# Optimization experiments

Hardware: AMD Instinct MI355X
Metric: run time of the kernel (lower is better)

Reference implementation:

```python
"""Hybrid parallel-head-group backbone for a flow-matching generator over latent tokens.

Two trunk layers; each layer = adaLN-modulated RMSNorm -> ONE combined input projection whose
columns are split among three parallel head groups (multi-head latent attention with a
decoupled 2-D axial rotary key, FNet-style 2-D Fourier mixing, short gated depthwise conv),
per-group RMSNorm, concatenation, ONE output projection, gated residual; then an adaLN-modulated
gated ConvFFN (depthwise width-3 conv on the gate branch). Context tokens form an un-noised
prefix processed by the same weights, modulated by c_ctx, reading only context tokens.

Inputs : x (BATCH, SEQ, D_MODEL), c (BATCH, D_MODEL), ctx (BATCH, CTX_LEN, D_MODEL), c_ctx (D_MODEL,)
         plus per-layer parameters stacked on a leading DEPTH axis.
Output : latent stream (BATCH, SEQ, D_MODEL).
"""
import jax, jax.numpy as jnp
from jax import lax

D_MODEL = 1024
BATCH = 8
SEQ = 2048
DEPTH = 2

CTX_LEN = 256
GRID_W = 64
MLA_HEADS = 4
QK_NOPE = 128
QK_ROPE = 64
V_DIM = 128
Q_LORA = 384
KV_LORA = 256
MLA_W = MLA_HEADS * V_DIM
FNET_GROUPS = 4
FNET_W = 256
CONV_W = 256
D_MIX = MLA_W + FNET_W + CONV_W
MLA_IN = Q_LORA + KV_LORA + QK_ROPE
D_IN = MLA_IN + FNET_W + 3 * CONV_W
D_FF = 2816
ROPE_THETA = 10000.0
Q_BLOCK = 128
EPS = 1e-6
SM_SCALE = (QK_NOPE + QK_ROPE) ** -0.5


def rmsnorm(x, g):
    xf = x.astype(jnp.float32)
    y = xf * lax.rsqrt(jnp.mean(xf * xf, axis=-1, keepdims=True) + EPS)
    return (y * g.astype(jnp.float32)).astype(x.dtype)


def modulate(h, shift, scale):
    return h * (1 + scale) + shift


def dwconv3(x, w, b):
    xp = jnp.pad(x, ((0, 0), (1, 1), (0, 0)))
    return xp[:, :-2] * w[0] + xp[:, 1:-1] * w[1] + xp[:, 2:] * w[2] + b


def axial_rope_tables(n_tokens):
    rows = n_tokens // GRID_W
    r = jnp.repeat(jnp.arange(rows), GRID_W).astype(jnp.float32)
    cidx = jnp.tile(jnp.arange(GRID_W), rows).astype(jnp.float32)
    half = QK_ROPE // 2
    inv = ROPE_THETA ** (-jnp.arange(0, half, 2, dtype=jnp.float32) / half)
    ang = jnp.stack([r[:, None] * inv, cidx[:, None] * inv], axis=1)
    return jnp.cos(ang), jnp.sin(ang)


def apply_axial_rope(x, cos, sin):
    shp = x.shape
    xf = x.astype(jnp.float32).reshape(shp[:-1] + (2, 2, QK_ROPE // 4))
    x1, x2 = xf[..., 0, :], xf[..., 1, :]
    out = jnp.stack([x1 * cos - x2 * sin, x1 * sin + x2 * cos], axis=-2)
    return out.reshape(shp).astype(x.dtype)


def mla_project(p, w_uq, q_norm_g, w_ukv, kv_norm_g, rope):
    cq = rmsnorm(p[..., :Q_LORA], q_norm_g)
    ckv = rmsnorm(p[..., Q_LORA:Q_LORA + KV_LORA], kv_norm_g)
    k_rope = p[..., Q_LORA + KV_LORA:]
    q = jnp.einsum('blr,rhd->blhd', cq, w_uq)
    kv = jnp.einsum('blr,rhd->blhd', ckv, w_ukv)
    q_nope, q_rope = q[..., :QK_NOPE], q[..., QK_NOPE:]
    k_nope, v = kv[..., :QK_NOPE], kv[..., QK_NOPE:]
    if rope is not None:
        cos, sin = rope
        q_rope = apply_axial_rope(q_rope, cos[:, None], sin[:, None])
        k_rope = apply_axial_rope(k_rope, cos, sin)
    return q_nope, q_rope, k_nope, k_rope, v


def mla_attend(q_n, q_r, k_n, k_r, v):
    s = (jnp.einsum('bqhd,bkhd->bhqk', q_n, k_n)
         + jnp.einsum('bqhr,bkr->bhqk', q_r, k_r)).astype(jnp.float32) * SM_SCALE
    p = jax.nn.softmax(s, axis=-1).astype(v.dtype)
    return jnp.einsum('bhqk,bkhd->bqhd', p, v)


def mla_attend_blocked(q_n, q_r, k_n, k_r, v):
    B, L, H, _ = q_n.shape
    nb = L // Q_BLOCK
    qn_b = jnp.moveaxis(q_n.reshape(B, nb, Q_BLOCK, H, QK_NOPE), 1, 0)
    qr_b = jnp.moveaxis(q_r.reshape(B, nb, Q_BLOCK, H, QK_ROPE), 1, 0)
    out = lax.map(lambda qs: mla_attend(qs[0], qs[1], k_n, k_r, v), (qn_b, qr_b))
    return jnp.moveaxis(out, 0, 1).reshape(B, L, H * V_DIM)


def fourier_mix(u):
    B, L, _ = u.shape
    ug = u.astype(jnp.float32).reshape(B, L, FNET_GROUPS, FNET_W // FNET_GROUPS)
    y = jnp.fft.fft2(ug, axes=(1, 3), norm='ortho').real
    return y.reshape(B, L, FNET_W).astype(u.dtype)


def short_gated_conv(p, w, b):
    bg, cg, xv = p[..., :CONV_W], p[..., CONV_W:2 * CONV_W], p[..., 2 * CONV_W:]
    return bg * dwconv3(cg * xv, w, b)


def merge_groups(att, p_rest, sconv_w, sconv_b, out_norm_g, w_out):
    y_f = fourier_mix(p_rest[..., :FNET_W])
    y_c = short_gated_conv(p_rest[..., FNET_W:], sconv_w, sconv_b)
    y = jnp.concatenate([rmsnorm(att, out_norm_g[:MLA_W]),
                         rmsnorm(y_f, out_norm_g[MLA_W:MLA_W + FNET_W]),
                         rmsnorm(y_c, out_norm_g[MLA_W + FNET_W:])], axis=-1)
    return y @ w_out


def conv_ffn(x, shift, scale, g, w_up, cw, cb, w_down):
    h = modulate(rmsnorm(x, g), shift, scale)
    u = h @ w_up
    gate = dwconv3(u[..., :D_FF], cw, cb)
    return (jax.nn.silu(gate) * u[..., D_FF:]) @ w_down


def setup_inputs(seed: int = 0) -> dict:
    key = jax.random.key(seed)
    ks = jax.random.split(key, 24)
    f32 = jnp.float32
    nrm = lambda k, shp, s: jax.random.normal(k, shp, f32) * s
    L = DEPTH
    return {
        "x": nrm(ks[0], (BATCH, SEQ, D_MODEL), 1.0),
        "c": nrm(ks[1], (BATCH, D_MODEL), 1.0),
        "ctx": nrm(ks[2], (BATCH, CTX_LEN, D_MODEL), 1.0),
        "c_ctx": nrm(ks[3], (D_MODEL,), 1.0),
        "ada_w": nrm(ks[4], (L, D_MODEL, 6 * D_MODEL), D_MODEL ** -0.5),
        "ada_b": nrm(ks[5], (L, 6 * D_MODEL), 0.02),
        "norm1_g": 1.0 + nrm(ks[6], (L, D_MODEL), 0.02),
        "w_in": nrm(ks[7], (L, D_MODEL, D_IN), D_MODEL ** -0.5),
        "q_norm_g": 1.0 + nrm(ks[8], (L, Q_LORA), 0.02),
        "kv_norm_g": 1.0 + nrm(ks[9], (L, KV_LORA), 0.02),
        "w_uq": nrm(ks[10], (L, Q_LORA, MLA_HEADS, QK_NOPE + QK_ROPE), Q_LORA ** -0.5),
        "w_ukv": nrm(ks[11], (L, KV_LORA, MLA_HEADS, QK_NOPE + V_DIM), KV_LORA ** -0.5),
        "sconv_w": nrm(ks[12], (L, 3, CONV_W), 3 ** -0.5),
        "sconv_b": nrm(ks[13], (L, CONV_W), 0.02),
        "out_norm_g": 1.0 + nrm(ks[14], (L, D_MIX), 0.02),
        "w_out": nrm(ks[15], (L, D_MIX, D_MODEL), D_MIX ** -0.5),
        "norm2_g": 1.0 + nrm(ks[16], (L, D_MODEL), 0.02),
        "w_up": nrm(ks[17], (L, D_MODEL, 2 * D_FF), D_MODEL ** -0.5),
        "ffconv_w": nrm(ks[18], (L, 3, D_FF), 3 ** -0.5),
        "ffconv_b": nrm(ks[19], (L, D_FF), 0.02),
        "w_down": nrm(ks[20], (L, D_FF, D_MODEL), D_FF ** -0.5),
        "final_g": 1.0 + nrm(ks[21], (D_MODEL,), 0.02),
    }


def reference(x, c, ctx, c_ctx, ada_w, ada_b, norm1_g, w_in, q_norm_g, kv_norm_g, w_uq, w_ukv,
              sconv_w, sconv_b, out_norm_g, w_out, norm2_g, w_up, ffconv_w, ffconv_b, w_down,
              final_g):
    B, S, _ = x.shape
    rope = axial_rope_tables(S)
    x_lat, x_ctx = x, ctx
    for l in range(DEPTH):
        last = l == DEPTH - 1
        mod_l = (jax.nn.silu(c) @ ada_w[l] + ada_b[l])[:, None, :]
        mod_c = (jax.nn.silu(c_ctx) @ ada_w[l] + ada_b[l])[None, None, :]
        sh1, sc1, ga1, sh2, sc2, ga2 = jnp.split(mod_l, 6, axis=-1)
        csh1, csc1, cga1, csh2, csc2, cga2 = jnp.split(mod_c, 6, axis=-1)

        p_lat = modulate(rmsnorm(x_lat, norm1_g[l]), sh1, sc1) @ w_in[l]
        p_ctx = modulate(rmsnorm(x_ctx, norm1_g[l]), csh1, csc1) @ w_in[l]
        ql_n, ql_r, kl_n, kl_r, vl = mla_project(p_lat[..., :MLA_IN], w_uq[l], q_norm_g[l],
                                                 w_ukv[l], kv_norm_g[l], rope)
        qc_n, qc_r, kc_n, kc_r, vc = mla_project(p_ctx[..., :MLA_IN], w_uq[l], q_norm_g[l],
                                                 w_ukv[l], kv_norm_g[l], None)
        k_n = jnp.concatenate([kc_n, kl_n], axis=1)
        k_r = jnp.concatenate([kc_r, kl_r], axis=1)
        v = jnp.concatenate([vc, vl], axis=1)
        att_lat = mla_attend_blocked(ql_n, ql_r, k_n, k_r, v)
        y_lat = merge_groups(att_lat, p_lat[..., MLA_IN:], sconv_w[l], sconv_b[l],
                             out_norm_g[l], w_out[l])
        x_lat_new = x_lat + ga1 * y_lat
        if not last:
            att_ctx = mla_attend(qc_n, qc_r, kc_n, kc_r, vc).reshape(B, -1, MLA_W)
            y_ctx = merge_groups(att_ctx, p_ctx[..., MLA_IN:], sconv_w[l], sconv_b[l],
                                 out_norm_g[l], w_out[l])
            x_ctx = x_ctx + cga1 * y_ctx
        x_lat = x_lat_new

        x_lat = x_lat + ga2 * conv_ffn(x_lat, sh2, sc2, norm2_g[l], w_up[l], ffconv_w[l],
                                       ffconv_b[l], w_down[l])
        if not last:
            x_ctx = x_ctx + cga2 * conv_ffn(x_ctx, csh2, csc2, norm2_g[l], w_up[l], ffconv_w[l],
                                            ffconv_b[l], w_down[l])
    return rmsnorm(x_lat, final_g)
```

## Files before the change

### kernel.hip

```cpp
#include <hip/hip_runtime.h>
#include <hip/hip_bf16.h>
#include <cstdio>
#include <cstdint>
#include <cmath>
namespace pg8 {
#define PG8_LAS __attribute__((address_space(3)))
typedef unsigned short bf16_t;
typedef short bf16x8 __attribute__((ext_vector_type(8)));
typedef float f32x4 __attribute__((ext_vector_type(4)));
typedef float f32x2 __attribute__((ext_vector_type(2)));
typedef unsigned u32x4 __attribute__((ext_vector_type(4)));
typedef unsigned u32x2 __attribute__((ext_vector_type(2)));
constexpr int BM = 256, BK = 64, HALF = 128, HTB = HALF * BK * 2  , STAGE_BYTES = 8 * HTB, NXCD = 8, WGM = 8;

__host__ __device__ __forceinline__ int lds_byte(int r, int c) { const int st = (r >> 4) * 2 + (c >> 5), rr = r & 15, cc = c & 31, ob = rr * 64 + cc * 2; return st * 1024 + (ob ^ (((ob >> 9) & 1) << 5)); }
__host__ __device__ __forceinline__ void stage_rc(int b, int& R, int& C) { const int st = b / 1024, sb = b % 1024, swz = sb ^ (((sb >> 9) & 1) << 5); R = (st >> 1) * 16 + swz / 64; C = (st & 1) * 32 + (swz % 64) / 2; }
__host__ __device__ __forceinline__ int perm32(int rho) { const int n = rho >> 4, i = rho & 15; return 8 * (i >> 2) + 4 * n + (i & 3); }

struct Unit { int pm, pn, arow, kofs, kofb, nt, aux; };
struct Gemm { const bf16_t* A; const bf16_t* Bt; int nM, nN, ldb, lda; };

struct StaticOrder {
    int nM, nN, nwg, G, c, ntk;
    __device__ __forceinline__ void init(int nM_, int nN_, int G_, int c_, int K_) { nM = nM_; nN = nN_; nwg = nM * nN; G = G_; c = c_; ntk = K_ / BK; }
    __device__ __forceinline__ bool next_mn(int i, int& pm, int& pn) const {
        const long L = (long)i * G + c; if (L >= nwg) return false;
        int wgid = (int)L; { const int q = nwg / NXCD, r = nwg % NXCD, xcd = wgid % NXCD, off = wgid / NXCD; wgid = (xcd < r ? xcd * (q + 1) : r * (q + 1) + (xcd - r) * q) + off; }
        const int nig = WGM * nN, gid = wgid / nig, fm = gid * WGM, gsz = (nM - fm) < WGM ? (nM - fm) : WGM;
        pm = fm + ((wgid % nig) % gsz); pn = (wgid % nig) / gsz; return true;
    }
    typedef Unit UnitT;
    __device__ __forceinline__ bool next(int i, Unit& u) const { if (!next_mn(i, u.pm, u.pn)) return false; u.arow = u.pm * BM; u.kofs = 0; u.kofb = 0; u.nt = ntk; u.aux = 0; return true; }
};

__device__ __forceinline__ unsigned cvt_pk_bf16(float lo, float hi) { unsigned r; asm volatile("v_cvt_pk_bf16_f32 %0, %1, %2" : "=v"(r) : "v"(lo), "v"(hi)); return r; }

template <class Epi, class Sched>
__device__ __forceinline__ void gemm_phase(PG8_LAS unsigned char* lds, const Gemm g, const Sched& S, const Epi& E) {
    int tid = threadIdx.x; asm volatile("" : "+v"(tid));
    const int wid = __builtin_amdgcn_readfirstlane(tid >> 6), lane = tid & 63, wr = wid >> 2, wc = wid & 3, fr = lane & 15, fq = lane >> 4;
    const int K = g.ldb, lda = g.lda;
    unsigned voffA[2], voffB[2];
#pragma unroll
    for (int i = 0; i < 2; ++i) { int R, C; stage_rc(tid * 16 + i * 8192, R, C); const int Rb = Epi::PERM ? ((R & ~31) + perm32(R & 31)) : R;
        voffA[i] = (unsigned)(R * lda + C) * 2u; voffB[i] = (unsigned)(Rb * K + C) * 2u; }
    const size_t kstep = (size_t)(BK * 2);
    const size_t hstepA = (size_t)HALF * lda * 2, hstepB = (size_t)HALF * K * 2;
    const size_t tstepB = 2 * hstepB;
    const unsigned ldsw = (unsigned)wid * 1024u;
    const int aoff = lds_byte(wr * 64 + fr, fq * 8), boff = lds_byte(wc * 32 + fr, fq * 8);
#define PG8_SA(b, h) (((b) * 2 + (h)) * HTB)
#define PG8_SB(b, h) ((4 + (b) * 2 + (h)) * HTB)
#define PG8_STAGE(bufoff, gbase, voff) do { _Pragma("unroll") for (int _i = 0; _i < 2; ++_i) \
        __builtin_amdgcn_global_load_lds((const unsigned*)((const char*)(gbase) + (voff)[_i]), (PG8_LAS unsigned*)(lds + (bufoff) + ldsw + _i * 8192), 16, 0, 0); } while (0)
#define PG8_LDA(dst, b, h) do { _Pragma("unroll") for (int m = 0; m < 4; ++m) _Pragma("unroll") for (int k = 0; k < 2; ++k) dst[m][k] = *(const PG8_LAS bf16x8*)(lds + PG8_SA(b, h) + aoff + m * 2048 + k * 1024); } while (0)
#define PG8_LDB(dst, b, h) do { _Pragma("unroll") for (int n = 0; n < 2; ++n) _Pragma("unroll") for (int k = 0; k < 2; ++k) dst[n][k] = *(const PG8_LAS bf16x8*)(lds + PG8_SB(b, h) + boff + n * 2048 + k * 1024); } while (0)
#define PG8_MMA(ai, bj, At, Bt) do { __builtin_amdgcn_s_setprio(1); _Pragma("unroll") for (int m = 0; m < 4; ++m) _Pragma("unroll") for (int n = 0; n < 2; ++n) _Pragma("unroll") for (int k = 0; k < 2; ++k) \
        acc[ai][bj][m][n] = __builtin_amdgcn_mfma_f32_16x16x32_bf16(Bt[n][k], At[m][k], acc[ai][bj][m][n], 0, 0, 0); __builtin_amdgcn_s_setprio(0); } while (0)
#define PG8_WAIT_V(n) asm volatile("s_waitcnt vmcnt(" #n ")" ::: "memory")
#define PG8_WAIT_L(n) asm volatile("s_waitcnt lgkmcnt(" #n ")" ::: "memory")
#define PG8_BAR __builtin_amdgcn_s_barrier()
#define PG8_SCHED __builtin_amdgcn_sched_barrier(0)
    typename Sched::UnitT cur, nxt; int ui = 0;
    if (!S.next(0, cur)) return;
    f32x4 acc[2][2][4][2];
#pragma unroll
    for (int a = 0; a < 2; ++a)
#pragma unroll
        for (int b = 0; b < 2; ++b)
#pragma unroll
            for (int m = 0; m < 4; ++m)
#pragma unroll
                for (int n = 0; n < 2; ++n) acc[a][b][m][n] = (f32x4){0.f, 0.f, 0.f, 0.f};
    bf16x8 At[4][2], B0[2][2], B1[2][2];
    const char* cA = (const char*)g.A + (ptrdiff_t)cur.arow * (ptrdiff_t)(lda * 2) + cur.kofs * 2; const char* cB = (const char*)g.Bt + (size_t)cur.pn * tstepB + cur.kofb * 2;
    if constexpr (Epi::PREFETCH) E.prefetch(cur, wid, lane);
    PG8_STAGE(PG8_SB(0, 0), cB, voffB); PG8_STAGE(PG8_SB(0, 1), cB + hstepB, voffB); PG8_STAGE(PG8_SA(0, 0), cA, voffA); PG8_STAGE(PG8_SA(0, 1), cA + hstepA, voffA);
    if (wr == 1) PG8_BAR;
    PG8_WAIT_V(2); PG8_BAR;
    PG8_STAGE(PG8_SB(1, 0), cB + kstep, voffB); PG8_STAGE(PG8_SA(1, 0), cA + kstep, voffA); PG8_STAGE(PG8_SB(1, 1), cB + hstepB + kstep, voffB);
    PG8_WAIT_V(6); PG8_BAR;
    for (;;) {
        const bool has_next = S.next(ui + 1, nxt);
        const char* nA = has_next ? (const char*)g.A + (ptrdiff_t)nxt.arow * (ptrdiff_t)(lda * 2) + nxt.kofs * 2 : cA; const char* nB = has_next ? (const char*)g.Bt + (size_t)nxt.pn * tstepB + nxt.kofb * 2 : cB;
        const int nt = cur.nt;
        for (int t = 0; t < nt; t += 2) {
            const bool last = (t == nt - 2);
            const char* a1 = cA + (size_t)(t + 1) * kstep;
            const char* a2 = last ? nA : cA + (size_t)(t + 2) * kstep; const char* b2 = last ? nB : cB + (size_t)(t + 2) * kstep;
            const char* a3 = a2 + kstep; const char* b3 = b2 + kstep;
            PG8_LDB(B0, 0, 0); PG8_LDB(B1, 0, 1); PG8_SCHED; PG8_LDA(At, 0, 0); PG8_STAGE(PG8_SA(1, 1), a1 + hstepA, voffA);
            PG8_WAIT_V(8); PG8_WAIT_L(0); PG8_BAR; PG8_MMA(0, 0, At, B0); PG8_MMA(0, 1, At, B1); PG8_BAR; PG8_SCHED;
            PG8_LDA(At, 0, 1); PG8_STAGE(PG8_SB(0, 0), b2, voffB); PG8_STAGE(PG8_SB(0, 1), b2 + hstepB, voffB); PG8_STAGE(PG8_SA(0, 0), a2, voffA);
            PG8_WAIT_V(8); PG8_WAIT_L(0); PG8_BAR; PG8_MMA(1, 0, At, B0); PG8_MMA(1, 1, At, B1); PG8_BAR; PG8_SCHED;
            PG8_LDB(B0, 1, 0); PG8_LDB(B1, 1, 1); PG8_SCHED; PG8_LDA(At, 1, 0); PG8_STAGE(PG8_SA(0, 1), a2 + hstepA, voffA);
            PG8_WAIT_V(8); PG8_WAIT_L(0); PG8_BAR; PG8_MMA(0, 0, At, B0); PG8_MMA(0, 1, At, B1); PG8_BAR; PG8_SCHED;
            PG8_LDA(At, 1, 1); PG8_STAGE(PG8_SB(1, 0), b3, voffB); PG8_STAGE(PG8_SB(1, 1), b3 + hstepB, voffB); PG8_STAGE(PG8_SA(1, 0), a3, voffA);
            PG8_WAIT_V(8); PG8_WAIT_L(0); PG8_BAR; PG8_MMA(1, 0, At, B0); PG8_MMA(1, 1, At, B1); PG8_BAR; PG8_SCHED;
        }
        if (wr == 0) PG8_BAR;
        E(acc, cur, wr, wc, fr, fq);
        if (!has_next) break;
        if constexpr (Epi::PREFETCH) E.prefetch(nxt, wid, lane);
#pragma unroll
        for (int a = 0; a < 2; ++a)
#pragma unroll
            for (int b = 0; b < 2; ++b)
#pragma unroll
                for (int m = 0; m < 4; ++m)
#pragma unroll
                    for (int n = 0; n < 2; ++n) acc[a][b][m][n] = (f32x4){0.f, 0.f, 0.f, 0.f};
        cur = nxt; cA = nA; cB = nB; ++ui;
        if (wr == 1) PG8_BAR;
    }
    PG8_WAIT_V(0);
    PG8_BAR;
#undef PG8_SA
#undef PG8_SB
#undef PG8_STAGE
#undef PG8_LDA
#undef PG8_LDB
#undef PG8_MMA
#undef PG8_WAIT_V
#undef PG8_WAIT_L
#undef PG8_BAR
#undef PG8_SCHED
}
}
namespace pg8 {
constexpr float RMS_EPS = 1e-6f;
template <class T> __device__ __forceinline__ T gld(const void* base, unsigned boff) { return *(const T*)((const char*)base + boff); }
template <class T> __device__ __forceinline__ void gst(void* base, unsigned boff, T v) { *(T*)((char*)base + boff) = v; }
constexpr int EX_XF = 0, EX_XL = 512, EX_CW = 1024, EX_RS = 1536, EX_BL = 1792, EX_SSX = 2304, EX_FLOATS = 6400;
constexpr int MLAT_ = 16384;
__device__ __forceinline__ void dma_ssx(const float* ssx, int arow, PG8_LAS float* xb, int wid, int lane) {
#pragma unroll
    for (int i = 0; i < 2; ++i) { const int ch = 2 * wid + i;
        __builtin_amdgcn_global_load_lds((const unsigned*)((const char*)ssx + (ptrdiff_t)arow * 64 + ch * 1024 + lane * 16), (PG8_LAS unsigned*)(xb + EX_SSX + ch * 256), 16, 0, 0); }
}
__device__ __forceinline__ void rs_from_ssx(PG8_LAS float* xb, int t) {
    if (t < 256) { const PG8_LAS f32x4* p = (const PG8_LAS f32x4*)(xb + EX_SSX + t * 16); const f32x4 a = p[0], b = p[1], c = p[2], d = p[3];
        const float ss = (((a[0] + a[1]) + (a[2] + a[3])) + ((b[0] + b[1]) + (b[2] + b[3]))) + (((c[0] + c[1]) + (c[2] + c[3])) + ((d[0] + d[1]) + (d[2] + d[3])));
        xb[EX_RS + t] = __builtin_amdgcn_rsqf(ss * (1.0f / 1024.0f) + RMS_EPS); }
}

struct EpiWin {
    static constexpr bool PERM = true, PREFETCH = true;
    bf16_t* O; int ldc; float* ssq;
    const float* ssx; const float* pb;
    PG8_LAS float* xb;
    __device__ __forceinline__ void prefetch(const Unit& u, int wid, int lane) const {
        if (ssx == nullptr) return;
        dma_ssx(ssx, u.arow, xb, wid, lane);
        if (wid == 0) __builtin_amdgcn_global_load_lds((const unsigned*)(pb + (u.pm < 64 ? (u.pm >> 3) : 8) * 2048 + u.pn * BM + lane * 4), (PG8_LAS unsigned*)(xb + EX_BL), 16, 0, 0);
    }
    __device__ __forceinline__ void operator()(const f32x4 (&acc)[2][2][4][2], const Unit& u, int wr, int wc, int fr_in, int fq_in) const {
        int t_ = threadIdx.x; asm volatile("" : "+v"(t_)); const int fr = t_ & 15, fq = (t_ >> 4) & 3; (void)fr_in; (void)fq_in;
        const int row0 = u.pm * BM + wr * 64 + fr; const int col0 = u.pn * BM + wc * 32 + 8 * fq; const int tc0 = wc * 32 + 8 * fq;
        const bool fused = ssx != nullptr;
        if (fused) { rs_from_ssx(xb, t_); asm volatile("s_waitcnt lgkmcnt(0)" ::: "memory"); __builtin_amdgcn_s_barrier(); asm volatile("" ::: "memory"); }
        f32x4 bv[2][2];
#pragma unroll
        for (int bj = 0; bj < 2; ++bj)
#pragma unroll
            for (int n = 0; n < 2; ++n) bv[bj][n] = fused ? *(const PG8_LAS f32x4*)(xb + EX_BL + tc0 + bj * HALF + 4 * n) : (f32x4){0.f, 0.f, 0.f, 0.f};
#pragma unroll
        for (int ai = 0; ai < 2; ++ai)
#pragma unroll
            for (int m = 0; m < 4; ++m) { const int tr = ai * HALF + wr * 64 + m * 16 + fr; const int row = u.pm * BM + tr; const unsigned ob = ((unsigned)row * (unsigned)ldc + (unsigned)col0) * 2u;
                const float rs = fused ? xb[EX_RS + tr] : 1.0f;
#pragma unroll
                for (int bj = 0; bj < 2; ++bj) { const f32x4 v0 = acc[ai][bj][m][0] * rs + bv[bj][0], v1 = acc[ai][bj][m][1] * rs + bv[bj][1];
                    u32x4 w; w.x = cvt_pk_bf16(v0[0], v0[1]); w.y = cvt_pk_bf16(v0[2], v0[3]); w.z = cvt_pk_bf16(v1[0], v1[1]); w.w = cvt_pk_bf16(v1[2], v1[3]);
                    gst<u32x4>(O, ob + bj * HALF * 2, w);
                    const int hf = 2 * u.pn + bj;
                    if (hf < 5) {
                        float s = (v0[0] * v0[0] + v0[1] * v0[1]) + (v0[2] * v0[2] + v0[3] * v0[3]) + (v1[0] * v1[0] + v1[1] * v1[1]) + (v1[2] * v1[2] + v1[3] * v1[3]);
                        s += __shfl_xor(s, 16); s += __shfl_xor(s, 32);
                        if (fq == 0) gst<float>(ssq, ((unsigned)row * 20u + hf * 4 + wc) * 4u, s);
                    } }
                if (m & 1) asm volatile("" ::: "memory"); }
        if (fused) { asm volatile("s_waitcnt lgkmcnt(0)" ::: "memory"); __builtin_amdgcn_s_barrier(); asm volatile("" ::: "memory"); }
        (void)row0;
    }
};

struct EpiFold {
    static constexpr bool PERM = true, PREFETCH = false;
    bf16_t* WinT; unsigned lstride;
    __device__ __forceinline__ void operator()(const f32x4 (&acc)[2][2][4][2], const Unit& u, int wr, int wc, int fr_in, int fq_in) const {
        int t_ = threadIdx.x; asm volatile("" : "+v"(t_)); const int fr = t_ & 15, fq = (t_ >> 4) & 3; (void)fr_in; (void)fq_in;
        bf16_t* O = WinT + (size_t)(u.pn >> 2) * lstride;
        const int row0 = 768 + u.pm * BM + wr * 64 + fr; const int col0 = (u.pn & 3) * BM + wc * 32 + 8 * fq;
#pragma unroll
        for (int ai = 0; ai < 2; ++ai)
#pragma unroll
            for (int m = 0; m < 4; ++m) { const unsigned ob = ((unsigned)(row0 + ai * HALF + m * 16) * 1024u + (unsigned)col0) * 2u;
#pragma unroll
                for (int bj = 0; bj < 2; ++bj) { const f32x4 v0 = acc[ai][bj][m][0], v1 = acc[ai][bj][m][1];
                    u32x4 w; w.x = cvt_pk_bf16(v0[0], v0[1]); w.y = cvt_pk_bf16(v0[2], v0[3]); w.z = cvt_pk_bf16(v1[0], v1[1]); w.w = cvt_pk_bf16(v1[2], v1[3]);
                    gst<u32x4>(O, ob + bj * HALF * 2, w); } }
    }
};

struct EpiQKV {
    static constexpr bool PERM = true, PREFETCH = true;
    bf16_t* Q; bf16_t* Kb; bf16_t* Vb; const float* ssq; const float* ropec; const float* ropes; PG8_LAS float* xb;
    __device__ __forceinline__ void prefetch(const Unit& u, int wid, int lane) const {
#pragma unroll
        for (int i = 0; i < 3; ++i) { const int ch = 3 * wid + i;
            if (ch < 20) __builtin_amdgcn_global_load_lds((const unsigned*)((const char*)ssq + (size_t)u.arow * 80 + ch * 1024 + lane * 16), (PG8_LAS unsigned*)(xb + 512 + ch * 256), 16, 0, 0); }
    }
    __device__ __forceinline__ void operator()(const f32x4 (&acc)[2][2][4][2], const Unit& u, int wr, int wc, int fr_in, int fq_in) const {
        int t_ = threadIdx.x; asm volatile("" : "+v"(t_)); const int fr = t_ & 15, fq = (t_ >> 4) & 3; (void)fr_in; (void)fq_in;
        if (t_ < 256) { const PG8_LAS float* p = xb + 512 + t_ * 20; float sq = 0.f, sk = 0.f;
#pragma unroll
            for (int i = 0; i < 12; ++i) sq += p[i];
#pragma unroll
            for (int i = 12; i < 20; ++i) sk += p[i];
            xb[t_] = __builtin_amdgcn_rsqf(sq * (1.0f / 384.0f) + RMS_EPS); xb[256 + t_] = __builtin_amdgcn_rsqf(sk * (1.0f / 256.0f) + RMS_EPS); }
        asm volatile("s_waitcnt lgkmcnt(0)" ::: "memory"); __builtin_amdgcn_s_barrier(); asm volatile("" ::: "memory");
        const int cw = wc * 32 + 8 * fq;
        if (u.pn < 3) {
            const bool lat = u.pm < 64;
#pragma unroll
            for (int ai = 0; ai < 2; ++ai)
#pragma unroll
                for (int m = 0; m < 4; ++m) { const int tr = ai * HALF + wr * 64 + m * 16 + fr; const int row = u.pm * BM + tr; const float rs = xb[tr]; const int t = row & 2047;
#pragma unroll
                    for (int bj = 0; bj < 2; ++bj) { const int gcol = u.pn * BM + bj * HALF + wc * 32;
                        const int w = gcol % 192; f32x4 x1 = acc[ai][bj][m][0] * rs, x2 = acc[ai][bj][m][1] * rs;
                        if (lat && w >= 128) { const int pos = (w >= 160) ? (t & 63) : (t >> 6);
                            const unsigned rb = (unsigned)(pos * 16 + 4 * fq) * 4u; const f32x4 c = gld<f32x4>(ropec, rb), s = gld<f32x4>(ropes, rb);
                            const f32x4 y1 = x1 * c - x2 * s, y2 = x1 * s + x2 * c; x1 = y1; x2 = y2; }
                        u32x4 o; o.x = cvt_pk_bf16(x1[0], x1[1]); o.y = cvt_pk_bf16(x1[2], x1[3]); o.z = cvt_pk_bf16(x2[0], x2[1]); o.w = cvt_pk_bf16(x2[2], x2[3]);
                        gst<u32x4>(Q, ((unsigned)row * 768u + (unsigned)(gcol + 8 * fq)) * 2u, o); }
                    if (m & 1) asm volatile("" ::: "memory"); }
        } else {
            const int h = u.pn - 3;
#pragma unroll
            for (int ai = 0; ai < 2; ++ai)
#pragma unroll
                for (int m = 0; m < 4; ++m) { const int tr = ai * HALF + wr * 64 + m * 16 + fr; const int row = u.pm * BM + tr; const float rs = xb[256 + tr];
#pragma unroll
                    for (int bj = 0; bj < 2; ++bj) { const f32x4 v0 = acc[ai][bj][m][0] * rs, v1 = acc[ai][bj][m][1] * rs;
                        u32x4 w; w.x = cvt_pk_bf16(v0[0], v0[1]); w.y = cvt_pk_bf16(v0[2], v0[3]); w.z = cvt_pk_bf16(v1[0], v1[1]); w.w = cvt_pk_bf16(v1[2], v1[3]);
                        if (bj == 0) gst<u32x4>(Kb, ((unsigned)row * 768u + (unsigned)(192 * h + cw)) * 2u, w);
                        else gst<u32x4>(Vb, ((unsigned)row * 512u + (unsigned)(128 * h + cw)) * 2u, w); }
                    if (m & 1) asm volatile("" ::: "memory"); }
        }
        asm volatile("s_waitcnt lgkmcnt(0)" ::: "memory"); __builtin_amdgcn_s_barrier(); asm volatile("" ::: "memory");
    }
};

struct EpiFnet {
    static constexpr bool PERM = true, PREFETCH = false;
    bf16_t* Y; int rowbase, seqlen; float scale; unsigned slice_stride;
    __device__ __forceinline__ void operator()(const f32x4 (&acc)[2][2][4][2], const Unit& u, int wr, int wc, int fr_in, int fq_in) const {
        int t_ = threadIdx.x; asm volatile("" : "+v"(t_)); const int fr = t_ & 15, fq = (t_ >> 4) & 3; (void)fr_in; (void)fq_in;
        const int k0 = u.pm * BM + wr * 64 + fr; const int cw = wc * 32 + 8 * fq;
        bf16_t* Yb = Y + (size_t)(u.kofs >> 10) * slice_stride;
#pragma unroll
        for (int ai = 0; ai < 2; ++ai)
#pragma unroll
            for (int m = 0; m < 4; ++m) { const int row = rowbase + u.pn * seqlen + k0 + ai * HALF + m * 16; const unsigned yb = ((unsigned)row * 256u + (unsigned)cw) * 2u;
#pragma unroll
                for (int bj = 0; bj < 2; ++bj) { const f32x4 v0 = acc[ai][bj][m][0] * scale, v1 = acc[ai][bj][m][1] * scale;
                    u32x4 w; w.x = cvt_pk_bf16(v0[0], v0[1]); w.y = cvt_pk_bf16(v0[2], v0[3]); w.z = cvt_pk_bf16(v1[0], v1[1]); w.w = cvt_pk_bf16(v1[2], v1[3]);
                    gst<u32x4>(Yb, yb + bj * HALF * 2, w); } }
    }
};

template <bool F32BASE> struct EpiRes {
    static constexpr bool PERM = true, PREFETCH = false;
    const float* base_lat; const float* base_ctx;
    bf16_t* X; const float* mod; int gofs;
    const float* png; const float* pscmod; int pscofs;
    const float* ng; const float* scmod; int scofs; float* ssx;
    float gmul;
    bf16_t* part;
    __device__ __forceinline__ void operator()(const f32x4 (&acc)[2][2][4][2], const Unit& u, int wr, int wc, int fr_in, int fq_in) const {
        int t_ = threadIdx.x; asm volatile("" : "+v"(t_)); const int fr = t_ & 15, fq = (t_ >> 4) & 3; (void)fr_in; (void)fq_in;
        if (part != nullptr && u.pm >= 64) {
            const int sl = u.aux;
            const int prow0 = (u.pm - 64) * BM + wr * 64 + fr; const int pcol0 = u.pn * BM + wc * 32 + 8 * fq; bf16_t* pb_ = part + (size_t)sl * (2048u * 1024u);
#pragma unroll
            for (int ai = 0; ai < 2; ++ai)
#pragma unroll
                for (int m = 0; m < 4; ++m) { const unsigned off = ((unsigned)(prow0 + ai * HALF + m * 16) * 1024u + (unsigned)pcol0) * 2u;
#pragma unroll
                    for (int bj = 0; bj < 2; ++bj) { const f32x4 v0 = acc[ai][bj][m][0], v1 = acc[ai][bj][m][1];
                        u32x4 w; w.x = cvt_pk_bf16(v0[0], v0[1]); w.y = cvt_pk_bf16(v0[2], v0[3]); w.z = cvt_pk_bf16(v1[0], v1[1]); w.w = cvt_pk_bf16(v1[2], v1[3]);
                        gst<u32x4>(pb_, off + (unsigned)(bj * HALF) * 2u, w); } }
            return;
        }
        const bool lat = u.pm < 64; const int r = lat ? (u.pm >> 3) : 8;
        constexpr bool f32base = F32BASE; const float* bf = lat ? base_lat : base_ctx;
        const float* gate = mod + r * 6144 + gofs;
        const int frow0 = (lat ? u.pm : u.pm - 64) * BM + wr * 64 + fr; const int col0 = u.pn * BM + wc * 32 + 8 * fq;
        const int grow0 = u.pm * BM + wr * 64 + fr;
        const bool scaled = ng != nullptr;
        float ss[8];
#pragma unroll
        for (int q = 0; q < 8; ++q) ss[q] = 0.f;
#pragma unroll
        for (int bj = 0; bj < 2; ++bj) {
            f32x4 gv[2], gs[2], gp[2];
#pragma unroll
            for (int n = 0; n < 2; ++n) { const unsigned cb = (unsigned)(col0 + bj * HALF + n * 4) * 4u; gv[n] = gld<f32x4>(gate, cb) * gmul;
                gs[n] = scaled ? gld<f32x4>(ng, cb) * (gld<f32x4>(scmod, (unsigned)(r * 6144 + scofs) * 4u + cb) + 1.0f) : (f32x4){1.f, 1.f, 1.f, 1.f};
                if constexpr (!f32base) { const f32x4 d = gld<f32x4>(png, cb) * (gld<f32x4>(pscmod, (unsigned)(r * 6144 + pscofs) * 4u + cb) + 1.0f);
                    gp[n] = (f32x4){__builtin_amdgcn_rcpf(d[0]), __builtin_amdgcn_rcpf(d[1]), __builtin_amdgcn_rcpf(d[2]), __builtin_amdgcn_rcpf(d[3])}; }
                else gp[n] = (f32x4){1.f, 1.f, 1.f, 1.f}; }
#pragma unroll
            for (int ai = 0; ai < 2; ++ai) {
                f32x4 x0[4], x1[4];
#pragma unroll
                for (int m = 0; m < 4; ++m) { const unsigned o2 = ((unsigned)(grow0 + ai * HALF + m * 16) * 1024u + (unsigned)(col0 + bj * HALF)) * 2u;
                    const unsigned fo = ((unsigned)(frow0 + ai * HALF + m * 16) * 1024u + (unsigned)(col0 + bj * HALF)) * 4u;
                    if constexpr (f32base) { x0[m] = gld<f32x4>(bf, fo); x1[m] = gld<f32x4>(bf, fo + 16u); }
                    else { const u32x4 bw = gld<u32x4>(X, o2); x0[m] = __builtin_bit_cast(f32x4, (u32x4){bw.x << 16, bw.x & 0xffff0000u, bw.y << 16, bw.y & 0xffff0000u});
                        x1[m] = __builtin_bit_cast(f32x4, (u32x4){bw.z << 16, bw.z & 0xffff0000u, bw.w << 16, bw.w & 0xffff0000u}); } }
                asm volatile("" ::: "memory");
#pragma unroll
                for (int m = 0; m < 4; ++m) { const unsigned o2 = ((unsigned)(grow0 + ai * HALF + m * 16) * 1024u + (unsigned)(col0 + bj * HALF)) * 2u;
                    f32x4 y0 = x0[m], y1 = x1[m];
                    if constexpr (!f32base) { y0 = y0 * gp[0]; y1 = y1 * gp[1]; }
                    y0 = y0 + gv[0] * acc[ai][bj][m][0]; y1 = y1 + gv[1] * acc[ai][bj][m][1];
                    ss[ai * 4 + m] += ((y0[0] * y0[0] + y0[1] * y0[1]) + (y0[2] * y0[2] + y0[3] * y0[3])) + ((y1[0] * y1[0] + y1[1] * y1[1]) + (y1[2] * y1[2] + y1[3] * y1[3]));
                    asm volatile("" : "+v"(ss[ai * 4 + m]));
                    const f32x4 h0 = y0 * gs[0], h1 = y1 * gs[1];
                    u32x4 hw; hw.x = cvt_pk_bf16(h0[0], h0[1]); hw.y = cvt_pk_bf16(h0[2], h0[3]); hw.z = cvt_pk_bf16(h1[0], h1[1]); hw.w = cvt_pk_bf16(h1[2], h1[3]);
                    gst<u32x4>(X, o2, hw); }
                asm volatile("" ::: "memory"); }
        }
        if (scaled) {
#pragma unroll
            for (int q = 0; q < 8; ++q) { float s = ss[q]; s += __shfl_xor(s, 16); s += __shfl_xor(s, 32);
                if (fq == 0) gst<float>(ssx, ((unsigned)(grow0 + (q >> 2) * HALF + (q & 3) * 16) * 16u + (unsigned)(4 * u.pn + wc)) * 4u, s); } }
    }
};

#ifndef DPP_UP
#define DPP_UP 0x121
#define DPP_DN 0x12F
#endif
struct UnitUp : Unit { int nrows; };
struct EpiUp {
    static constexpr bool PERM = true, PREFETCH = true;
    bf16_t* act; const float* cw; const float* cb; PG8_LAS float* xb;
    const float* ssx; const float* ub;
    __device__ __forceinline__ void prefetch(const UnitUp& u, int wid, int lane) const {
        dma_ssx(ssx, u.arow, xb, wid, lane);
        { const int arr = wid >> 1, half = wid & 1; const float* src = (arr < 3 ? cw + arr * 2816 : cb) + u.pn * HALF + half * 64 + lane;
          __builtin_amdgcn_global_load_lds((const unsigned*)src, (PG8_LAS unsigned*)(xb + EX_CW + arr * 128 + half * 64), 4, 0, 0); }
        if (wid < 2) { const int a0 = u.arow < 0 ? 0 : u.arow; const int b0 = a0 >= MLAT_ ? 8 : (a0 >> 11); const int bb_ = b0 + wid > 8 ? 8 : b0 + wid;
            __builtin_amdgcn_global_load_lds((const unsigned*)(ub + bb_ * 5632 + u.pn * BM + lane * 4), (PG8_LAS unsigned*)(xb + EX_BL + wid * 256), 16, 0, 0); }
    }
    __device__ __forceinline__ void operator()(f32x4 (&acc)[2][2][4][2], const UnitUp& u, int wr, int wc, int fr_in, int fq_in) const {
        int t_ = threadIdx.x; asm volatile("" : "+v"(t_)); const int fr = t_ & 15, fq = (t_ >> 4) & 3; (void)fr_in; (void)fq_in;
        const int lane = fq * 16 + fr;
        const int ccol = wc * 32 + 8 * fq;
        const int gc = u.pn * HALF + ccol;
        PG8_LAS float* CW = xb + EX_CW;
        unsigned rowflags;
        { unsigned pmask = 0u;
          const int a0 = u.arow < 0 ? 0 : u.arow, e0 = u.arow + 255;
          const int seam = (a0 >= MLAT_) ? (1 << 30) : (((a0 >> 11) + 1) << 11);
          const bool straddle = e0 >= seam;
          const PG8_LAS float* bl = xb + EX_BL + ccol;
          const f32x4 ug0 = *(const PG8_LAS f32x4*)(bl), ug1 = *(const PG8_LAS f32x4*)(bl + 4), uv0 = *(const PG8_LAS f32x4*)(bl + HALF), uv1 = *(const PG8_LAS f32x4*)(bl + HALF + 4);
#pragma unroll
          for (int ai = 0; ai < 2; ++ai)
#pragma unroll
            for (int m = 0; m < 4; ++m) { const int tr = ai * HALF + wr * 64 + m * 16 + fr; const int g = u.arow + tr;
                const int pos = g < MLAT_ ? (g & 2047) : ((g - MLAT_) & 255); const int last = g < MLAT_ ? 2047 : 255;
                if (pos == 0) pmask |= 1u << (4 * ai + m); if (pos == last) pmask |= 256u << (4 * ai + m);
                const f32x4 s4 = *(const PG8_LAS f32x4*)(xb + EX_SSX + tr * 16 + 4 * fq); float ssr = (s4[0] + s4[1]) + (s4[2] + s4[3]); ssr += __shfl_xor(ssr, 16); ssr += __shfl_xor(ssr, 32);
                const float rs = __builtin_amdgcn_rsqf(ssr * (1.0f / 1024.0f) + RMS_EPS);
                acc[ai][0][m][0] = acc[ai][0][m][0] * rs + ug0; acc[ai][0][m][1] = acc[ai][0][m][1] * rs + ug1;
                acc[ai][1][m][0] = acc[ai][1][m][0] * rs + uv0; acc[ai][1][m][1] = acc[ai][1][m][1] * rs + uv1; }
          if (straddle) {
              const f32x4 dg0 = *(const PG8_LAS f32x4*)(bl + 256) - ug0, dg1 = *(const PG8_LAS f32x4*)(bl + 260) - ug1, dv0 = *(const PG8_LAS f32x4*)(bl + 256 + HALF) - uv0, dv1 = *(const PG8_LAS f32x4*)(bl + 260 + HALF) - uv1;
#pragma unroll
              for (int ai = 0; ai < 2; ++ai)
#pragma unroll
                for (int m = 0; m < 4; ++m) { const int g = u.arow + ai * HALF + wr * 64 + m * 16 + fr; const float sel = (g >= seam) ? 1.0f : 0.0f;
                    acc[ai][0][m][0] += dg0 * sel; acc[ai][0][m][1] += dg1 * sel; acc[ai][1][m][0] += dv0 * sel; acc[ai][1][m][1] += dv1 * sel; } }
          rowflags = pmask; }
        PG8_LAS float* XF = xb + EX_XF; PG8_LAS float* XL = xb + EX_XL;
        const bool isF = (fr == 0), isL = (fr == 15);
#pragma unroll
        for (int ai = 0; ai < 2; ++ai) { const int blk = 2 * ai + wr;
            f32x4 s0, s1;
#pragma unroll
            for (int e = 0; e < 4; ++e) { s0[e] = isF ? acc[ai][0][0][0][e] : acc[ai][0][3][0][e]; s1[e] = isF ? acc[ai][0][0][1][e] : acc[ai][0][3][1][e]; }
            PG8_LAS float* dst = xb + (isF ? EX_XF : EX_XL) + blk * 128 + ccol;
            if (isF || isL) { *(PG8_LAS f32x4*)dst = s0; *(PG8_LAS f32x4*)(dst + 4) = s1; } }
        asm volatile("s_waitcnt lgkmcnt(0)" ::: "memory"); __builtin_amdgcn_s_barrier(); asm volatile("" ::: "memory");
        const int lup = (lane & 48) | ((lane - 1) & 15), ldn = (lane & 48) | ((lane + 1) & 15);
#pragma unroll
        for (int ai = 0; ai < 2; ++ai) { const int blk = 2 * ai + wr;
#pragma unroll
            for (int n = 0; n < 2; ++n) {
                const f32x4 w0 = *(const PG8_LAS f32x4*)(CW + ccol + 4 * n), w1 = *(const PG8_LAS f32x4*)(CW + 128 + ccol + 4 * n), w2 = *(const PG8_LAS f32x4*)(CW + 256 + ccol + 4 * n), bb = *(const PG8_LAS f32x4*)(CW + 384 + ccol + 4 * n);
                f32x4 xprev = (f32x4){0.f, 0.f, 0.f, 0.f}, xnext = (f32x4){0.f, 0.f, 0.f, 0.f};
                if (blk > 0) xprev = *(const PG8_LAS f32x4*)(XL + (blk - 1) * 128 + ccol + 4 * n);
                if (blk < 3) xnext = *(const PG8_LAS f32x4*)(XF + (blk + 1) * 128 + ccol + 4 * n);
#pragma unroll
                for (int e = 0; e < 4; ++e) {
                    float cur[4], up[4], dn[4];
#pragma unroll
                    for (int m = 0; m < 4; ++m) cur[m] = acc[ai][0][m][n][e];
#pragma unroll
                    for (int m = 0; m < 4; ++m) {
                        const float tu = isL ? (m > 0 ? cur[m > 0 ? m - 1 : 0] : xprev[e]) : cur[m];
                        const float td = isF ? (m < 3 ? cur[m < 3 ? m + 1 : 3] : xnext[e]) : cur[m];
                        up[m] = __shfl(tu, lup); dn[m] = __shfl(td, ldn); }
                    float rr[4];
#pragma unroll
                    for (int m = 0; m < 4; ++m) { const float upv = ((rowflags >> (4 * ai + m)) & 1u) ? 0.f : up[m], dnv = ((rowflags >> (8 + 4 * ai + m)) & 1u) ? 0.f : dn[m];
                        const float cv = w0[e] * upv + w1[e] * cur[m] + w2[e] * dnv + bb[e];
                        const float sg = cv * __builtin_amdgcn_rcpf(1.0f + __expf(-cv));
                        rr[m] = sg * acc[ai][1][m][n][e]; }
                    asm volatile("" : "+v"(rr[0]), "+v"(rr[1]), "+v"(rr[2]), "+v"(rr[3]));
#pragma unroll
                    for (int m = 0; m < 4; ++m) acc[ai][0][m][n][e] = rr[m];
                }
            }
#pragma unroll
            for (int m = 0; m < 4; ++m) { const int tr = ai * HALF + wr * 64 + m * 16 + fr; const int g = u.arow + tr;
                if (tr >= 1 && tr <= 254 && g < u.nrows) { const f32x4 v0 = acc[ai][0][m][0], v1 = acc[ai][0][m][1];
                    u32x4 w; w.x = cvt_pk_bf16(v0[0], v0[1]); w.y = cvt_pk_bf16(v0[2], v0[3]); w.z = cvt_pk_bf16(v1[0], v1[1]); w.w = cvt_pk_bf16(v1[2], v1[3]);
                    gst<u32x4>(act, ((unsigned)g * 2816u + (unsigned)gc) * 2u, w); } }
            asm volatile("" ::: "memory");
        }
        asm volatile("s_waitcnt lgkmcnt(0)" ::: "memory"); __builtin_amdgcn_s_barrier(); asm volatile("" ::: "memory");
    }
};
}
namespace att {
using bf16x8 = __attribute__((ext_vector_type(8))) short;
using s16x4  = __attribute__((ext_vector_type(4))) short;
using f32x16 = __attribute__((ext_vector_type(16))) float;
using u32x4  = __attribute__((ext_vector_type(4))) unsigned;
typedef unsigned short bf16_t;
constexpr int NW = 8, QBLK = 32, KVBLK = 64;
constexpr int LDQ = 768, LDK = 768, LDV = 512, LDO = 512;
constexpr float SCALE = 0.07216878364870322f;
constexpr float THR = 8.f;
constexpr int SHM_V = KVBLK * 128 * 2, SHM_K = KVBLK * 192 * 2;
constexpr int OFF_V = 0, OFF_K = 2 * SHM_V, OFF_WS = 2 * SHM_V + 2 * SHM_K, OFF_QR = OFF_WS + NW * 64 * 4, SHM_ATTN = OFF_QR + NW * 4096;
#define KSWZ(row, colB) ((row) * 384 + ((colB) ^ (((row) & 7) << 4)))
#define SBAR() __builtin_amdgcn_sched_barrier(0)
__device__ __forceinline__ int crow(int r, int hi) { return (r & 3) + 8 * (r >> 2) + 4 * hi; }
__device__ __forceinline__ unsigned cvtpk(float lo, float hi) { unsigned r; asm volatile("v_cvt_pk_bf16_f32 %0, %1, %2" : "=v"(r) : "v"(lo), "v"(hi)); return r; }

__device__ __forceinline__ void partialSM(f32x16& p0, f32x16& p1, float& m_reg, float& mn, float& alpha) {
  constexpr float C = SCALE * 1.4426950408889634f;
  float pmax = p0[0];
#pragma unroll
  for (int r = 1; r < 16; ++r) pmax = fmaxf(pmax, p0[r]);
#pragma unroll
  for (int r = 0; r < 16; ++r) pmax = fmaxf(pmax, p1[r]);
  { auto rr = __builtin_amdgcn_permlane32_swap(__float_as_uint(pmax), __float_as_uint(pmax), false, false);
    pmax = fmaxf(__uint_as_float(rr[0]), __uint_as_float(rr[1])); }
  if (__builtin_expect(__all(pmax - m_reg <= THR / SCALE), 1)) { mn = m_reg; alpha = 1.f; }
  else { mn = fmaxf(m_reg, pmax); alpha = __builtin_amdgcn_exp2f((m_reg - mn) * C); m_reg = mn; }
  float mnC = -mn * C;
#pragma unroll
  for (int r = 0; r < 16; ++r) p0[r] = fmaf(p0[r], C, mnC);
#pragma unroll
  for (int r = 0; r < 16; ++r) p1[r] = fmaf(p1[r], C, mnC);
#pragma unroll
  for (int r = 0; r < 16; ++r) p0[r] = __builtin_amdgcn_exp2f(p0[r]);
}
__device__ __forceinline__ void finishSM(f32x16& p0, f32x16& p1, float alpha, float& l_reg, bf16x8& pa0, bf16x8& pa1, bf16x8& pa2, bf16x8& pa3) {
#pragma unroll
  for (int r = 0; r < 16; ++r) p1[r] = __builtin_amdgcn_exp2f(p1[r]);
  float ps = 0;
#pragma unroll
  for (int r = 0; r < 16; ++r) ps += p0[r];
#pragma unroll
  for (int r = 0; r < 16; ++r) ps += p1[r];
  { auto rr = __builtin_amdgcn_permlane32_swap(__float_as_uint(ps), __float_as_uint(ps), false, false);
    ps = __uint_as_float(rr[0]) + __uint_as_float(rr[1]); }
  l_reg = l_reg * alpha + ps;
#define PK4(P, BASE, OUT) do { unsigned a0 = cvtpk(P[BASE + 0], P[BASE + 1]), a1 = cvtpk(P[BASE + 2], P[BASE + 3]);   \
    unsigned b0 = cvtpk(P[BASE + 4], P[BASE + 5]), b1 = cvtpk(P[BASE + 6], P[BASE + 7]);                              \
    auto r0 = __builtin_amdgcn_permlane32_swap(a0, b0, false, false); auto r1 = __builtin_amdgcn_permlane32_swap(a1, b1, false, false); \
    u32x4 w = {r0[0], r1[0], r0[1], r1[1]}; OUT = *reinterpret_cast<bf16x8*>(&w); } while (0)
  PK4(p0, 0, pa0); PK4(p0, 8, pa1); PK4(p1, 0, pa2); PK4(p1, 8, pa3);
#undef PK4
}
__device__ __forceinline__ void qkt(f32x16& p0, f32x16& p1, const char* Ks, const bf16x8* qr, const char* Qr, int r32, int hi) {
  p0 = f32x16{}; p1 = f32x16{};
#pragma unroll
  for (int d0 = 0; d0 < 12; ++d0) { int cb = (d0 * 16 + hi * 8) * 2;
    bf16x8 b0 = *reinterpret_cast<const bf16x8*>(Ks + KSWZ(r32, cb));
    bf16x8 b1 = *reinterpret_cast<const bf16x8*>(Ks + KSWZ(32 + r32, cb));
    bf16x8 q;
    if (d0 < 8) q = qr[d0];
    else q = *reinterpret_cast<const bf16x8*>(Qr + r32 * 128 + ((((d0 - 8) * 16 + hi * 8) * 2) ^ ((r32 & 7) << 4)));
    p0 = __builtin_amdgcn_mfma_f32_32x32x16_bf16(b0, q, p0, 0, 0, 0);
    p1 = __builtin_amdgcn_mfma_f32_32x32x16_bf16(b1, q, p1, 0, 0, 0); }
}
__device__ __forceinline__ int v_st(int k, int c) { const int kk = (k & ~0xC) | ((k & 4) << 1) | ((k & 8) >> 1); return ((kk >> 3) * 4 + (c >> 5)) * 512 + ((kk & 7) * 32 + (c & 31)) * 2; }
__device__ __forceinline__ int v_rd_base(int lane) { return ((lane & 3) << 3) | (((lane >> 2) & 3) << 6) | (((lane >> 4) & 1) << 5) | (((lane >> 5) & 1) << 8); }
constexpr int v_rd_off(int d0, int ks, int half) { return d0 * 512 + ks * 4096 + half * 2048; }
template <int OFF> __device__ __forceinline__ s16x4 tr_read(int vb) {
  s16x4 r; asm volatile("ds_read_b64_tr_b16 %0, %1 offset:%2" : "=&v"(r) : "v"(vb), "i"(OFF) : "memory"); return r;
}
template <int D0> __device__ __forceinline__ void pv_one(f32x16& od, int vb, bf16x8 pa0, bf16x8 pa1, bf16x8 pa2, bf16x8 pa3) {
  const s16x4 l0 = tr_read<v_rd_off(D0, 0, 0)>(vb), h0 = tr_read<v_rd_off(D0, 0, 1)>(vb), l1 = tr_read<v_rd_off(D0, 1, 0)>(vb), h1 = tr_read<v_rd_off(D0, 1, 1)>(vb);
  const s16x4 l2 = tr_read<v_rd_off(D0, 2, 0)>(vb), h2 = tr_read<v_rd_off(D0, 2, 1)>(vb), l3 = tr_read<v_rd_off(D0, 3, 0)>(vb), h3 = tr_read<v_rd_off(D0, 3, 1)>(vb);
  asm volatile("s_waitcnt lgkmcnt(0)" ::: "memory"); SBAR();
#define PK(L, H) (bf16x8){L[0], L[1], L[2], L[3], H[0], H[1], H[2], H[3]}
  od = __builtin_amdgcn_mfma_f32_32x32x16_bf16(pa0, PK(l0, h0), od, 0, 0, 0);
  od = __builtin_amdgcn_mfma_f32_32x32x16_bf16(pa1, PK(l1, h1), od, 0, 0, 0);
  od = __builtin_amdgcn_mfma_f32_32x32x16_bf16(pa2, PK(l2, h2), od, 0, 0, 0);
  od = __builtin_amdgcn_mfma_f32_32x32x16_bf16(pa3, PK(l3, h3), od, 0, 0, 0);
#undef PK
}
__device__ __forceinline__ void pv_d0(f32x16* o, int vb, bf16x8 pa0, bf16x8 pa1, bf16x8 pa2, bf16x8 pa3) {
  pv_one<0>(o[0], vb, pa0, pa1, pa2, pa3); pv_one<1>(o[1], vb, pa0, pa1, pa2, pa3); pv_one<2>(o[2], vb, pa0, pa1, pa2, pa3); pv_one<3>(o[3], vb, pa0, pa1, pa2, pa3);
}

__device__ __forceinline__ void attn_unit(const bf16_t* __restrict__ Qb, const bf16_t* __restrict__ Kg, const bf16_t* __restrict__ Vg, bf16_t* __restrict__ Ob,
                                          int r0, int n0, int r1, int NT, char* lds) {
  int tid = threadIdx.x; asm volatile("" : "+v"(tid));
  const int wid = tid >> 6, lane = tid & 63, r32 = lane & 31, hi = lane >> 5;
  char* V_lds = lds + OFF_V; char* K_lds = lds + OFF_K;
  float* ws = (float*)(lds + OFF_WS) + wid * 64; float* li_l = ws; float* al_l = ws + 32;
  float m_reg = -1e30f, l_reg = 0; f32x16 o[4] = {}; bf16x8 qr[8];
  const bf16_t* Qw = Qb + (long)(wid * QBLK + r32) * LDQ + hi * 8;
  char* Qr = lds + OFF_QR + wid * 4096;
#pragma unroll
  for (int d0 = 0; d0 < 8; ++d0) qr[d0] = *reinterpret_cast<const bf16x8*>(Qw + d0 * 16);
#pragma unroll
  for (int d0 = 8; d0 < 12; ++d0) { const bf16x8 q = *reinterpret_cast<const bf16x8*>(Qw + d0 * 16);
    *reinterpret_cast<bf16x8*>(Qr + r32 * 128 + ((((d0 - 8) * 16 + hi * 8) * 2) ^ ((r32 & 7) << 4))) = q; }
  const int sr = tid >> 4, sc = (tid & 15) * 8, vst0 = v_st(sr, sc), vst1 = v_st(32 + sr, sc);
  unsigned kgo[3], kst[3];
#pragma unroll
  for (int i = 0; i < 3; ++i) { const int id = tid + 512 * i, kr_ = id / 24, kc_ = id % 24; kgo[i] = (unsigned)(kr_ * LDK + kc_ * 8) * 2u; kst[i] = (unsigned)KSWZ(kr_, kc_ * 16); }
  const unsigned vgo0 = (unsigned)(sr * LDV + sc) * 2u, vgo1 = vgo0 + 32u * LDV * 2u;
  const int vb0 = (int)(uintptr_t)V_lds + v_rd_base(lane);
  bf16x8 vs0, vs1, ks0, ks1, ks2;
#define TROW(j) ((j) < n0 ? r0 + 64 * (j) : r1 + 64 * ((j) - n0))
#define SLOAD(j) do { const long tr_ = TROW(j); const char* Vt = (const char*)(Vg + tr_ * LDV); const char* Kt = (const char*)(Kg + tr_ * LDK);     \
    vs0 = *reinterpret_cast<const bf16x8*>(Vt + vgo0); vs1 = *reinterpret_cast<const bf16x8*>(Vt + vgo1); \
    ks0 = *reinterpret_cast<const bf16x8*>(Kt + kgo[0]); ks1 = *reinterpret_cast<const bf16x8*>(Kt + kgo[1]); ks2 = *reinterpret_cast<const bf16x8*>(Kt + kgo[2]); } while (0)
#define SWRITE(b) do { *(bf16x8*)(V_lds + (b) * SHM_V + vst0) = vs0; *(bf16x8*)(V_lds + (b) * SHM_V + vst1) = vs1; \
    *(bf16x8*)(K_lds + (b) * SHM_K + kst[0]) = ks0; *(bf16x8*)(K_lds + (b) * SHM_K + kst[1]) = ks1; *(bf16x8*)(K_lds + (b) * SHM_K + kst[2]) = ks2; } while (0)
#define RESC(a) do { if (__any((a) < 1.f)) { if (hi == 0) al_l[r32] = (a); asm volatile("s_waitcnt lgkmcnt(0)" ::: "memory"); \
    _Pragma("unroll") for (int d = 0; d < 4; ++d) _Pragma("unroll") for (int r = 0; r < 16; ++r) o[d][r] *= al_l[crow(r, hi)]; } } while (0)
  f32x16 pA0, pA1, pB0, pB1; float mnA, mnB, alA, alB; bf16x8 pa0, pa1, pa2, pa3;
  SLOAD(0); asm volatile("s_waitcnt vmcnt(0)" ::: "memory"); SWRITE(0); __syncthreads();
  qkt(pA0, pA1, K_lds, qr, Qr, r32, hi); partialSM(pA0, pA1, m_reg, mnA, alA);
  SLOAD(1);
  asm volatile("s_waitcnt vmcnt(0)" ::: "memory"); SWRITE(1); __syncthreads();
  for (int j = 1; j + 1 < NT; j += 2) {
    SBAR(); qkt(pB0, pB1, K_lds + SHM_K, qr, Qr, r32, hi);
    finishSM(pA0, pA1, alA, l_reg, pa0, pa1, pa2, pa3); SBAR();
    SLOAD(j + 1); SBAR();
    pv_d0(o, vb0, pa0, pa1, pa2, pa3); partialSM(pB0, pB1, m_reg, mnB, alB);
    __syncthreads(); asm volatile("s_waitcnt vmcnt(0)" ::: "memory"); SWRITE(0);
    RESC(alB); __syncthreads();
    SBAR(); qkt(pA0, pA1, K_lds, qr, Qr, r32, hi);
    finishSM(pB0, pB1, alB, l_reg, pa0, pa1, pa2, pa3); SBAR();
    SLOAD(j + 2); SBAR();
    pv_d0(o, vb0 + SHM_V, pa0, pa1, pa2, pa3); partialSM(pA0, pA1, m_reg, mnA, alA);
    __syncthreads(); asm volatile("s_waitcnt vmcnt(0)" ::: "memory"); SWRITE(1);
    RESC(alA); __syncthreads();
  }
  SBAR(); qkt(pB0, pB1, K_lds + SHM_K, qr, Qr, r32, hi);
  finishSM(pA0, pA1, alA, l_reg, pa0, pa1, pa2, pa3); SBAR();
  pv_d0(o, vb0, pa0, pa1, pa2, pa3); partialSM(pB0, pB1, m_reg, mnB, alB);
  __syncthreads(); RESC(alB);
  finishSM(pB0, pB1, alB, l_reg, pa0, pa1, pa2, pa3); SBAR();
  pv_d0(o, vb0 + SHM_V, pa0, pa1, pa2, pa3);
  if (hi == 0) li_l[r32] = l_reg; asm volatile("s_waitcnt lgkmcnt(0)" ::: "memory");
  float rli[16];
#pragma unroll
  for (int r = 0; r < 16; ++r) rli[r] = __builtin_amdgcn_rcpf(li_l[crow(r, hi)]);
  __syncthreads();
  { bf16_t* stg = (bf16_t*)(lds + wid * 8192);
#pragma unroll
    for (int r = 0; r < 16; ++r) { const int orow = crow(r, hi);
#pragma unroll
      for (int d0 = 0; d0 < 4; ++d0) { const unsigned pk = cvtpk(o[d0][r] * rli[r], 0.f); stg[orow * 128 + d0 * 32 + r32] = (bf16_t)(pk & 0xffffu); } }
    asm volatile("s_waitcnt lgkmcnt(0)" ::: "memory");
    bf16_t* Ow = Ob + (long)(wid * QBLK) * LDO;
#pragma unroll
    for (int i = 0; i < 8; ++i) { const int row = i * 4 + (lane >> 4), ch = lane & 15; const u32x4 v = *(const u32x4*)(stg + row * 128 + ch * 8); *(u32x4*)(Ow + (long)row * LDO + ch * 8) = v; } }
  __syncthreads();
#undef TROW
#undef SLOAD
#undef SWRITE
#undef RESC
}
#undef KSWZ
#undef SBAR
}
constexpr int NWAVES = 8;
#ifndef MK_SPLIT
#define MK_SPLIT 0
#endif

constexpr int DM = 1024, NB = 8, SL = 2048, CL = 256, MLAT = NB * SL, MCTX = NB * CL, MT = MLAT + MCTX;
constexpr int NIN = 2048;
constexpr int FF = 2816, NUP = 2 * FF;
constexpr int NPH = 20;
constexpr float EPS = 1e-6f;

constexpr size_t MiB = 1u << 20;
constexpr size_t WS_CTL = 0, CTL_ZERO_BYTES = 64 * 1024;
constexpr size_t WS_MOD = 1 * MiB;
constexpr size_t WS_ROPE = 1 * MiB + 512 * 1024;
constexpr size_t WS_SSQ = 2 * MiB;
constexpr size_t WS_WIN = 4 * MiB, WIN_STRIDE = (size_t)NIN * DM * 2;
constexpr size_t WS_WQKV = 12 * MiB, WQKV_STRIDE = (size_t)1792 * 384 * 2;
constexpr size_t WS_WOUT = 15 * MiB, WOUT_STRIDE = (size_t)DM * DM * 2;
constexpr size_t WS_WUP = 19 * MiB, WUP_STRIDE = (size_t)NUP * DM * 2;
constexpr size_t WS_WDOWN = 41 * MiB, WDOWN_STRIDE = (size_t)DM * FF * 2;
constexpr size_t WS_DFT = 52 * MiB;
constexpr size_t WS_DFTC = 68 * MiB;
constexpr size_t WS_CST = 68 * MiB + 256 * 1024;
constexpr size_t WS_WF = 248 * MiB;
constexpr size_t WS_XCTX = 69 * MiB;
constexpr size_t WS_XN = 77 * MiB;
constexpr size_t WS_Q = WS_XN, WS_YC = WS_XN + 27 * MiB;
constexpr size_t WS_P = 113 * MiB;
constexpr size_t WS_YCAT = WS_P, WS_ACT = WS_P;
constexpr size_t WS_YFP = WS_P + 36 * MiB;
constexpr size_t WS_K = 185 * MiB;
constexpr size_t WS_V = 212 * MiB;
constexpr size_t WS_CPART = 212 * MiB;
constexpr size_t WS_ZT = 230 * MiB;
constexpr size_t WS_ZTC = WS_ZT + 16 * MiB;
constexpr size_t WS_YF = WS_ZT;
constexpr size_t WS_FTAB = WS_DFT;
constexpr size_t OUT_ATT = 36 * MiB;
constexpr size_t WS_SSX = 250 * MiB;
constexpr size_t WS_PB = 252 * MiB;
constexpr size_t WS_UB = 253 * MiB;
constexpr size_t WS_END = 254 * MiB;
static_assert(WS_WQKV + 2 * WQKV_STRIDE <= WS_WOUT && WS_WOUT + 2 * WOUT_STRIDE <= WS_WUP && WS_WUP + 2 * WUP_STRIDE <= WS_WDOWN && WS_WDOWN + 2 * WDOWN_STRIDE <= WS_DFT, "weights map");
static_assert(WS_SSQ + (size_t)MT * 80 <= WS_WIN && WS_XN + (size_t)MT * DM * 2 <= WS_P && WS_P + (size_t)MT * NIN * 2 <= WS_K && WS_K + (size_t)MT * 768 * 2 <= WS_V && WS_V + (size_t)MT * 512 * 2 <= WS_ZT, "activation map");
static_assert(WS_ACT + (size_t)MT * FF * 2 <= WS_V && WS_YC + (size_t)MT * 256 * 2 <= WS_P, "overlay map");
constexpr int CW_BAR = 4096;

constexpr int RING_OFF = 0, RING_BYTES = 131072;
constexpr int LDSCTL_OFF = RING_BYTES, MISC_OFF = LDSCTL_OFF + 320, PTR_OFF = LDSCTL_OFF + 512, EPIX_OFF = LDSCTL_OFF + 1024;
constexpr int LDS_BYTES = 163840;
static_assert(EPIX_OFF + 6400 * 4 <= LDS_BYTES, "LDS map");

#define GAS __attribute__((address_space(1)))
#define LAS __attribute__((address_space(3)))
typedef unsigned short bf16;
typedef unsigned v4u __attribute__((ext_vector_type(4)));
typedef unsigned v2u __attribute__((ext_vector_type(2)));
typedef float f32x4 __attribute__((ext_vector_type(4)));
typedef GAS unsigned gu32;
#define RLX_AGENT __ATOMIC_RELAXED, __HIP_MEMORY_SCOPE_AGENT
#define LDS_WAIT() asm volatile("s_waitcnt lgkmcnt(0)" ::: "memory")
#define VM_WAIT() asm volatile("s_waitcnt vmcnt(0)" ::: "memory")
__device__ __forceinline__ unsigned f2bf(float f) { unsigned u = __builtin_bit_cast(unsigned, f); return (u + 0x7fffu + ((u >> 16) & 1u)) >> 16; }
__device__ __forceinline__ unsigned pk2(float lo, float hi) { return f2bf(lo) | (f2bf(hi) << 16); }
__device__ __forceinline__ float bf2f(unsigned h) { return __builtin_bit_cast(float, h << 16); }

#define XB_TMO      128
#define XB_XCNT(j)  (256  + 64 * (j))
#define XB_XSUB(j)  (1280 + 64 * (j))
#define XB_XGEN(j)  (2304 + 64 * (j))
#define XB_TOP      3328
#define XB_TOPGEN   3392
#define XCD_BAR_WORDS 3456
#define XB_SPIN_CAP (1u << 20)
__device__ __forceinline__ unsigned xb_ld(unsigned* p)              { return __hip_atomic_load(p, __ATOMIC_RELAXED, __HIP_MEMORY_SCOPE_AGENT); }
__device__ __forceinline__ unsigned xb_add(unsigned* p, unsigned v) { return __hip_atomic_fetch_add(p, v, __ATOMIC_RELAXED, __HIP_MEMORY_SCOPE_AGENT); }
__device__ __forceinline__ unsigned xb_xcc_id() { return (unsigned)__builtin_amdgcn_s_getreg((3 << 11) | 20) & 0xFu; }
#define XB_SPIN(cond, bar) do { unsigned _sp = 0; while (cond) { __builtin_amdgcn_s_sleep(1); \
    if ((++_sp & 255u) == 0u) { if (xb_ld(&(bar)[XB_TMO])) break; if (_sp > XB_SPIN_CAP) { atomicAdd(&(bar)[XB_TMO], 1u); break; } } } } while (0)
struct XcdBarrier { unsigned* bar; unsigned x; volatile LAS unsigned* st; };
__device__ __forceinline__ XcdBarrier xcd_barrier_post(unsigned* bar, volatile LAS unsigned* st) {
    XcdBarrier b; b.bar = bar; b.x = xb_xcc_id(); b.st = st;
    if (threadIdx.x == 0) (void)xb_add(&bar[XB_XCNT(b.x)], 1u);
    return b;
}
__device__ __forceinline__ void xcd_barrier_complete(unsigned* bar, unsigned x, unsigned& nloc, unsigned& nx) {
    const unsigned G = gridDim.x * gridDim.y * gridDim.z;
    unsigned sum, cnt, mine, sp = 0u;
    for (;;) {
        sum = 0u; cnt = 0u; mine = 0u;
#pragma unroll
        for (unsigned j = 0; j < 16; ++j) { const unsigned c = xb_ld(&bar[XB_XCNT(j)]); sum += c; cnt += (c > 0u) ? 1u : 0u; mine = (j == x) ? c : mine; }
        if (sum == G) break;
        __builtin_amdgcn_s_sleep(1);
        if ((++sp & 255u) == 0u) { if (xb_ld(&bar[XB_TMO])) break; if (sp > XB_SPIN_CAP) { atomicAdd(&bar[XB_TMO], 1u); break; } }
    }
    nloc = mine > 0u ? mine : 1u; nx = cnt > 0u ? cnt : 1u;
}
__device__ __forceinline__ void xcd_barrier(const XcdBarrier& b) {
    asm volatile("s_waitcnt vmcnt(0)" ::: "memory");
    __syncthreads();
    if (threadIdx.x == 0) {
        unsigned* bar = b.bar;
        __builtin_amdgcn_s_waitcnt(0);
        unsigned nloc = b.st[0], nx = b.st[1];
        if (nloc == 0u) { xcd_barrier_complete(bar, b.x, nloc, nx); b.st[0] = nloc; b.st[1] = nx; }
        const unsigned old = xb_add(&bar[XB_XSUB(b.x)], 1u);
        const unsigned gen = old / nloc;
        if (old + 1u == (gen + 1u) * nloc) {
            __builtin_amdgcn_fence(__ATOMIC_RELEASE, "agent");
            asm volatile("s_waitcnt vmcnt(0)" ::: "memory");
            const unsigned og = xb_add(&bar[XB_TOP], 1u);
            const unsigned tg = og / nx;
            if (og + 1u == (tg + 1u) * nx) xb_add(&bar[XB_TOPGEN], 1u);
            else XB_SPIN(xb_ld(&bar[XB_TOPGEN]) == tg, bar);
            __builtin_amdgcn_fence(__ATOMIC_ACQUIRE, "agent");
            xb_add(&bar[XB_XGEN(b.x)], 1u);
            asm volatile("s_waitcnt vmcnt(0)" ::: "memory");
        } else {
            XB_SPIN(xb_ld(&bar[XB_XGEN(b.x)]) == gen, bar);
            __builtin_amdgcn_fence(__ATOMIC_ACQUIRE, "agent");
            asm volatile("s_waitcnt vmcnt(0)" ::: "memory");
        }
    }
    __syncthreads();
}

struct Args { const float* in[22]; float* out; unsigned char* ws; int ph_lo, ph_hi; };
enum { I_X = 0, I_C, I_CTX, I_CCTX, I_ADAW, I_ADAB, I_N1G, I_WIN, I_QNG, I_KVNG, I_WUQ, I_WUKV, I_SCW, I_SCB, I_ONG, I_WOUT, I_N2G, I_WUP, I_FCW, I_FCB, I_WDOWN, I_FING };

struct Frame {
    LAS unsigned char* lds; char* ldsg;
    volatile LAS unsigned* MISC;
    int tid, lane, wave, vcu, G, bx;
    unsigned char* ws; float* out;
};

__device__ __forceinline__ const float* inptr(const Frame& F, int i) {
    const LAS unsigned* T = (const LAS unsigned*)(F.lds + PTR_OFF) + 2 * i;
    const unsigned lo = __builtin_amdgcn_readfirstlane(T[0]), hi = __builtin_amdgcn_readfirstlane(T[1]);
    return (const float*)(const GAS float*)(((unsigned long long)hi << 32) | (unsigned long long)lo);
}
__device__ __forceinline__ float wave_sum(float v) {
#pragma unroll
    for (int o = 1; o < 64; o <<= 1) v += __shfl_xor(v, o);
    return v;
}

__device__ __host__ __forceinline__ int rope_slot(int d) { return 8 * ((d & 15) >> 2) + 4 * (d >> 4) + (d & 3); }
__device__ __forceinline__ void tr_item(const float* W, int ldw, int k0, int c0, bf16* WT, int ldt, int r0, const float* ks, LAS float* scr, int lane, bool ropeperm = false) {
    f32x4 v[8];
#pragma unroll
    for (int i = 0; i < 8; ++i) { const int kk = 8 * i + (lane >> 3); v[i] = *(const GAS f32x4*)(W + (size_t)(k0 + kk) * ldw + c0 + 4 * (lane & 7)); }
#pragma unroll
    for (int i = 0; i < 8; ++i) { const int kk = 8 * i + (lane >> 3); const float sc = ks ? ks[k0 + kk] : 1.0f; LAS float* d = scr + kk * 33 + 4 * (lane & 7);
        d[0] = v[i][0] * sc; d[1] = v[i][1] * sc; d[2] = v[i][2] * sc; d[3] = v[i][3] * sc; }
    LDS_WAIT(); asm volatile("" ::: "memory");
    const int c = lane & 7;
#pragma unroll
    for (int j = 0; j < 4; ++j) { const int n = (lane >> 3) + 8 * j; const LAS float* s = scr + (8 * c) * 33 + n;
        v4u o; o.x = pk2(s[0 * 33], s[1 * 33]); o.y = pk2(s[2 * 33], s[3 * 33]); o.z = pk2(s[4 * 33], s[5 * 33]); o.w = pk2(s[6 * 33], s[7 * 33]);
        *(GAS v4u*)(WT + (size_t)(r0 + (ropeperm ? rope_slot(n) : n)) * ldt + k0 + 8 * c) = o; }
    LDS_WAIT(); asm volatile("" ::: "memory");
}
__device__ __forceinline__ void p0_prologue(Frame& F, int sub, int defer, int gw, int NGW) {
    unsigned char* ws = F.ws;
    float* MOD = (float*)(ws + WS_MOD);
    if (F.bx < 192 && (sub & 1) && defer == 0) {
        const int l = F.bx / 96, cb = F.bx % 96;
        LAS float* S = (LAS float*)(F.lds + F.wave * 4608);
        const float* cin = inptr(F, I_C); const float* cctx = inptr(F, I_CCTX);
        for (int i = F.lane; i < 9 * 128; i += 64) { const int r = i >> 7, kk = i & 127, k = 128 * F.wave + kk; const float cv = (r < 8) ? cin[r * 1024 + k] : cctx[k]; S[i] = cv / (1.0f + __expf(-cv)); }
        LDS_WAIT(); asm volatile("" ::: "memory");
        f32x4 acc[9];
#pragma unroll
        for (int r = 0; r < 9; ++r) acc[r] = (f32x4){0.f, 0.f, 0.f, 0.f};
        const int kr = F.lane >> 4, cl = F.lane & 15;
        const float* W = inptr(F, I_ADAW) + (size_t)l * 1024 * 6144 + (size_t)(128 * F.wave) * 6144 + 64 * cb + 4 * cl;
#pragma unroll 8
        for (int i = 0; i < 32; ++i) { const int kk = 4 * i + kr; const f32x4 w = *(const f32x4*)(W + (size_t)kk * 6144);
#pragma unroll
            for (int r = 0; r < 9; ++r) acc[r] += w * S[r * 128 + kk]; }
        LAS float* RED = (LAS float*)(F.lds + 40960);
#pragma unroll
        for (int r = 0; r < 9; ++r)
#pragma unroll
            for (int e = 0; e < 4; ++e) { float v = acc[r][e]; v += __shfl_xor(v, 16); v += __shfl_xor(v, 32); if (kr == 0) RED[(F.wave * 9 + r) * 64 + 4 * cl + e] = v; }
        __syncthreads();
        for (int i = F.tid; i < 576; i += 512) { const int r = i >> 6, col = i & 63; float s = 0.f;
#pragma unroll
            for (int w = 0; w < 8; ++w) s += RED[(w * 9 + r) * 64 + col];
            MOD[(size_t)(l * 9 + r) * 6144 + 64 * cb + col] = s + inptr(F, I_ADAB)[l * 6144 + 64 * cb + col]; }
        __syncthreads();
    }
    if (F.bx == 255 % F.G && defer == 0) {
        float* RC = (float*)(ws + WS_ROPE); float* RS = RC + 1024;
        for (int idx = F.tid; idx < 1024; idx += 512) { const int pos = idx >> 4, i = idx & 15; const float inv = powf(10000.0f, -(float)(2 * i) / 32.0f); const float ang = (float)pos * inv; RC[idx] = cosf(ang); RS[idx] = sinf(ang); }
    }
    LAS float* scr = (LAS float*)(F.lds + F.wave * 16384);
    constexpr int I_WINA = 22 * 16, I_WINB = 24 * 16, I_PAD = 8, I_FOLD = 64, I_UQ = 6 * 24, I_UKV = 4 * 32, I_OUT = 16 * 32, I_UP = 16 * 176, I_DOWN = 44 * 32;
    constexpr int PER_LAYER = I_WINA + I_WINB + I_PAD + I_FOLD + I_UQ + I_UKV + I_OUT + I_UP + I_DOWN;
    constexpr int I_DFT = 224, I_DFTC = 256, I_CST = 512;
    constexpr int NITEMS = 2 * PER_LAYER + I_DFT + I_DFTC + I_CST;
    for (int it = gw; it < NITEMS; it += NGW) {
        int r = it;
        { int cat = 2; if (r < 2 * PER_LAYER) { const int q = r % PER_LAYER;
              cat = q < I_WINA + I_WINB + I_PAD ? 1 : q < I_WINA + I_WINB + I_PAD + I_FOLD ? 3 : q < I_WINA + I_WINB + I_PAD + I_FOLD + I_UQ + I_UKV + I_OUT ? 4 : q < PER_LAYER - I_DOWN ? 5 : 6; }
          if (!((sub >> cat) & 1)) continue;
          const int dcls = (r < 2 * PER_LAYER && cat >= 4) ? (r < PER_LAYER ? 1 : 2) : 0; if (dcls != defer) continue; }
        if (r < 2 * PER_LAYER) {
            const int l = r / PER_LAYER; r -= l * PER_LAYER;
            bf16* WinT = (bf16*)(ws + WS_WIN + l * WIN_STRIDE);
            const float* win = inptr(F, I_WIN) + (size_t)l * 1024 * 1728;
            if (r < I_WINA) { const int kb = r / 22, nb = r % 22; tr_item(win, 1728, 64 * kb, 32 * nb, WinT, 1024, 32 * nb, nullptr, scr, F.lane); continue; } r -= I_WINA;
            if (r < I_WINB) { const int kb = r / 24, nb = r % 24; tr_item(win, 1728, 64 * kb, 960 + 32 * nb, WinT, 1024, 1280 + 32 * nb, nullptr, scr, F.lane); continue; } r -= I_WINB;
            if (r < I_PAD) { const v4u z = {0u, 0u, 0u, 0u};
#pragma unroll
                for (int j = 0; j < 16; ++j) { const int q = j * 64 + F.lane; *(GAS v4u*)(WinT + (size_t)(704 + 8 * r + (q >> 7)) * 1024 + (q & 127) * 8) = z; } continue; } r -= I_PAD;
            if (r < I_FOLD) { bf16* WF = (bf16*)(ws + WS_WF) + (size_t)l * 1024 * 256;
#pragma unroll 4
                for (int i = 0; i < 16; ++i) { const int k = 16 * r + i; const f32x4 v = *(const GAS f32x4*)(win + (size_t)k * 1728 + 704 + 4 * F.lane);
                    v2u o; o.x = pk2(v[0], v[1]); o.y = pk2(v[2], v[3]); *(GAS v2u*)(WF + (size_t)k * 256 + 4 * F.lane) = o; } continue; } r -= I_FOLD;
            if (r < I_UQ) { const int kb = r / 24, nb = r % 24; tr_item(inptr(F, I_WUQ) + (size_t)l * 384 * 768, 768, 64 * kb, 32 * nb, (bf16*)(ws + WS_WQKV + l * WQKV_STRIDE), 384, 32 * nb, inptr(F, I_QNG) + l * 384, scr, F.lane, (nb % 6) >= 4); continue; } r -= I_UQ;
            if (r < I_UKV) { const int kb = r / 32, nb = r % 32; tr_item(inptr(F, I_WUKV) + (size_t)l * 256 * 1024, 1024, 64 * kb, 32 * nb, (bf16*)(ws + WS_WQKV + l * WQKV_STRIDE) + (size_t)768 * 384, 384, 32 * nb, inptr(F, I_KVNG) + l * 256, scr, F.lane); continue; } r -= I_UKV;
            if (r < I_OUT) { const int kb = r / 32, nb = r % 32; tr_item(inptr(F, I_WOUT) + (size_t)l * 1024 * 1024, 1024, 64 * kb, 32 * nb, (bf16*)(ws + WS_WOUT + l * WOUT_STRIDE), 1024, 32 * nb, inptr(F, I_ONG) + l * 1024, scr, F.lane); continue; } r -= I_OUT;
            if (r < I_UP) { const int kb = r / 176, nb = r % 176;
                const int j = nb >> 3, h = (nb >> 2) & 1, q = nb & 3;
                tr_item(inptr(F, I_WUP) + (size_t)l * 1024 * NUP, NUP, 64 * kb, h * FF + 128 * j + 32 * q, (bf16*)(ws + WS_WUP + l * WUP_STRIDE), 1024, 32 * nb, nullptr, scr, F.lane); continue; } r -= I_UP;
            { const int kb = r / 32, nb = r % 32; tr_item(inptr(F, I_WDOWN) + (size_t)l * FF * 1024, 1024, 64 * kb, 32 * nb, (bf16*)(ws + WS_WDOWN + l * WDOWN_STRIDE), FF, 32 * nb, nullptr, scr, F.lane); continue; }
        }
        r -= 2 * PER_LAYER;
        if (r < I_DFT) {
            if (r < 128) { const int ro = r >> 6, c = r & 63; bf16* D = (bf16*)(ws + WS_FTAB) + (size_t)r * 128; float v[2];
#pragma unroll
                for (int e = 0; e < 2; ++e) { const int k = 2 * F.lane + e, ri = k >> 6, s = k & 63; const float x = (float)((c * s) & 63) * (1.0f / 32.0f); const float C = cospif(x), S = sinpif(x);
                    v[e] = (ro == ri) ? C : (ro == 0 ? -S : S); }
                *(GAS unsigned*)(D + 2 * F.lane) = pk2(v[0], v[1]); continue; }
            if (r < 160) { const int a = r - 128, ro = F.lane >> 5, rr = F.lane & 31; const float x = (float)((a * rr) & 31) * (1.0f / 16.0f); const float v = ro ? -sinpif(x) : cospif(x);
                *(GAS unsigned short*)((bf16*)(ws + WS_FTAB + 32768) + (size_t)a * 64 + F.lane) = (unsigned short)(pk2(v, 0.f) & 0xffffu); continue; }
            { const int c = r - 160; if (F.lane < 32) { const float x = (float)(c * F.lane) * (1.0f / 1024.0f); pg8::f32x2 t; t.x = cospif(x); t.y = sinpif(x);
                *(GAS pg8::f32x2*)((float*)(ws + WS_FTAB + 40960) + (size_t)(c * 32 + F.lane) * 2) = t; } }
            continue; }
        r -= I_DFT;
        if (r >= I_DFTC) { r -= I_DFTC;
            const int sn = r >> 8, g = (r >> 6) & 3, k2 = r & 63; float v[4];
#pragma unroll
            for (int e = 0; e < 4; ++e) { const int j = 4 * F.lane + e; const float x = (float)((k2 * (j & 63)) & 63) * (1.0f / 32.0f); v[e] = ((j >> 6) == g) ? (sn ? sinpif(x) : cospif(x)) : 0.0f; }
            v2u o; o.x = pk2(v[0], v[1]); o.y = pk2(v[2], v[3]); *(GAS v2u*)((bf16*)(ws + WS_CST) + (size_t)r * 256 + 4 * F.lane) = o; continue; }
        { const int k1 = r; bf16* D = (bf16*)(ws + WS_DFTC) + (size_t)k1 * 512; const int n0 = 8 * F.lane; float v[8];
#pragma unroll
            for (int e = 0; e < 8; ++e) { const int n = n0 + e, n1 = n & 255; const float x = (float)((k1 * n1) & 255) * (1.0f / 128.0f); v[e] = (n < 256) ? cospif(x) : -sinpif(x); }
            v4u o; o.x = pk2(v[0], v[1]); o.y = pk2(v[2], v[3]); o.z = pk2(v[4], v[5]); o.w = pk2(v[6], v[7]); *(GAS v4u*)(D + n0) = o; }
    }
}

__device__ __forceinline__ void bias_item(const bf16* WT, int n, const float* mod  , int shofs, float* out, int N, int lane) {
    const v4u w0 = *(const GAS v4u*)(WT + (size_t)n * 1024 + 16 * lane), w1 = *(const GAS v4u*)(WT + (size_t)n * 1024 + 16 * lane + 8);
    float wv[16];
    wv[0] = bf2f(w0.x & 0xffffu); wv[1] = bf2f(w0.x >> 16); wv[2] = bf2f(w0.y & 0xffffu); wv[3] = bf2f(w0.y >> 16); wv[4] = bf2f(w0.z & 0xffffu); wv[5] = bf2f(w0.z >> 16); wv[6] = bf2f(w0.w & 0xffffu); wv[7] = bf2f(w0.w >> 16);
    wv[8] = bf2f(w1.x & 0xffffu); wv[9] = bf2f(w1.x >> 16); wv[10] = bf2f(w1.y & 0xffffu); wv[11] = bf2f(w1.y >> 16); wv[12] = bf2f(w1.z & 0xffffu); wv[13] = bf2f(w1.z >> 16); wv[14] = bf2f(w1.w & 0xffffu); wv[15] = bf2f(w1.w >> 16);
    for (int b = 0; b < 9; ++b) { const float* sh = mod + b * 6144 + shofs + 16 * lane; float a = 0.f;
#pragma unroll
        for (int q = 0; q < 4; ++q) { const f32x4 s = *(const f32x4*)(sh + 4 * q); a += (s[0] * wv[4 * q] + s[1] * wv[4 * q + 1]) + (s[2] * wv[4 * q + 2] + s[3] * wv[4 * q + 3]); }
        a = wave_sum(a); if (lane == 0) out[(size_t)b * N + n] = a; }
}
__device__ __forceinline__ void bias_phase(Frame& F, int which, int gw, int NGW) {
    const float* MODp = (const float*)(F.ws + WS_MOD);
    for (int it = gw; it < 2048 + 2 * 5632; it += NGW) {
        if (!((which >> (it < 2048 ? 0 : it < 2048 + 5632 ? 1 : 2)) & 1)) continue;
        if (it < 2048) bias_item((const bf16*)(F.ws + WS_WIN + WIN_STRIDE), it, MODp + 9 * 6144, 0, (float*)(F.ws + WS_PB) + 9 * 2048, 2048, F.lane);
        else { const int q = it - 2048, l = q / 5632, n = q % 5632; bias_item((const bf16*)(F.ws + WS_WUP + l * WUP_STRIDE), n, MODp + l * 9 * 6144, 3072, (float*)(F.ws + WS_UB) + (size_t)l * 9 * 5632, 5632, F.lane); }
    }
}

__device__ __forceinline__ void norm_mod_phase(Frame& F, const float* src_lat, const float* src_ctx, int nrows, const float* g, const float* mod  , int shofs, int scofs, int skip) {
    bf16* XN = (bf16*)(F.ws + WS_XN);
    if (F.bx < skip) return;
    const int gw = (F.bx - skip) * NWAVES + F.wave, NGW = (F.G - skip) * NWAVES;
    constexpr int R = 2;
    f32x4 v[R][4], w[R][4];
#define NM_LOAD(dst, r0_) do { _Pragma("unroll") for (int q = 0; q < R; ++q) { const int row = (r0_) + q * NGW; if (row < nrows) { const float* xr = row < MLAT ? src_lat + (size_t)row * DM : src_ctx + (size_t)(row - MLAT) * DM; \
        _Pragma("unroll") for (int j = 0; j < 4; ++j) dst[q][j] = *(const f32x4*)(xr + 256 * j + 4 * F.lane); } } } while (0)
    NM_LOAD(v, gw);
    for (int row0 = gw; row0 < nrows; row0 += R * NGW) {
        NM_LOAD(w, row0 + R * NGW);
#pragma unroll
        for (int q = 0; q < R; ++q) { const int row = row0 + q * NGW; if (row < nrows) {
            const int r = row < MLAT ? (row >> 11) : 8;
            const float* sh = mod + r * 6144 + shofs; const float* sc = mod + r * 6144 + scofs; float ss = 0.f;
#pragma unroll
            for (int j = 0; j < 4; ++j) ss += (v[q][j][0] * v[q][j][0] + v[q][j][1] * v[q][j][1]) + (v[q][j][2] * v[q][j][2] + v[q][j][3] * v[q][j][3]);
            const float rstd = 1.0f / sqrtf(wave_sum(ss) * (1.0f / DM) + EPS);
#pragma unroll
            for (int j = 0; j < 4; ++j) { const int c = 256 * j + 4 * F.lane; const f32x4 gg = *(const f32x4*)(g + c), s1 = *(const f32x4*)(sc + c), s0 = *(const f32x4*)(sh + c);
                const f32x4 h = (v[q][j] * rstd) * gg * (s1 + 1.0f) + s0;
                v2u o; o.x = pk2(h[0], h[1]); o.y = pk2(h[2], h[3]); *(GAS v2u*)(XN + (size_t)row * DM + c) = o; } } }
#pragma unroll
        for (int q = 0; q < R; ++q)
#pragma unroll
            for (int j = 0; j < 4; ++j) v[q][j] = w[q][j];
    }
#undef NM_LOAD
}
__device__ __forceinline__ void qkv_rows_phase(Frame& F, int l) {
    const bf16* P = (const bf16*)(F.ws + WS_P); bf16* Kb = (bf16*)(F.ws + WS_K); bf16* YC = (bf16*)F.out + (size_t)MT * 768;
    const float* RC = (const float*)(F.ws + WS_ROPE); const float* RS = RC + 1024;
    const float* scw = inptr(F, I_SCW) + l * 3 * 256; const float* scb = inptr(F, I_SCB) + l * 256;
    const int gw = F.vcu * NWAVES + F.wave, NGW = F.G * NWAVES;
    const int nrows_conv = (l == 0) ? MT : MLAT;
    for (int row = gw; row < MT; row += NGW) {
        const bool lat = row < MLAT; const int t = lat ? (row & 2047) : ((row - MLAT) & 255); const int L = lat ? SL : CL;
        const bf16* pr = P + (size_t)row * NIN;
        { const float v = bf2f(pr[640 + F.lane]); const float pv = __shfl_xor(v, 16); float o = v;
          if (lat) { const int j = F.lane, ax = j >> 5, i = j & 15, x2 = (j >> 4) & 1; const int pos = ax ? (t & 63) : (t >> 6); const float c = RC[pos * 16 + i], s = RS[pos * 16 + i];
              o = x2 ? (pv * s + v * c) : (v * c - pv * s); }
          const bf16 ob = (bf16)f2bf(o);
          const int slot = (F.lane & 32) + rope_slot(F.lane & 31);
#pragma unroll
          for (int h = 0; h < 4; ++h) Kb[(size_t)row * 768 + 192 * h + 128 + slot] = ob; }
        if (row < nrows_conv) { const int c = 4 * F.lane;
            const v2u bgv = *(const GAS v2u*)(pr + 1280 + c);
            const v2u cg1 = *(const GAS v2u*)(pr + 1536 + c), xv1 = *(const GAS v2u*)(pr + 1792 + c);
            v2u cg0 = {0u, 0u}, xv0 = {0u, 0u}, cg2 = {0u, 0u}, xv2 = {0u, 0u};
            if (t > 0) { cg0 = *(const GAS v2u*)(pr - NIN + 1536 + c); xv0 = *(const GAS v2u*)(pr - NIN + 1792 + c); }
            if (t < L - 1) { cg2 = *(const GAS v2u*)(pr + NIN + 1536 + c); xv2 = *(const GAS v2u*)(pr + NIN + 1792 + c); }
            const f32x4 w0 = *(const f32x4*)(scw + c), w1 = *(const f32x4*)(scw + 256 + c), w2 = *(const f32x4*)(scw + 512 + c), bb = *(const f32x4*)(scb + c);
            float y[4];
#pragma unroll
            for (int e = 0; e < 4; ++e) { const unsigned sh = (e & 1) * 16; const unsigned m = 0xffffu;
                const unsigned b_ = ((e < 2 ? bgv.x : bgv.y) >> sh) & m;
                const unsigned c0_ = ((e < 2 ? cg0.x : cg0.y) >> sh) & m, x0_ = ((e < 2 ? xv0.x : xv0.y) >> sh) & m;
                const unsigned c1_ = ((e < 2 ? cg1.x : cg1.y) >> sh) & m, x1_ = ((e < 2 ? xv1.x : xv1.y) >> sh) & m;
                const unsigned c2_ = ((e < 2 ? cg2.x : cg2.y) >> sh) & m, x2_ = ((e < 2 ? xv2.x : xv2.y) >> sh) & m;
                const float u0 = bf2f(c0_) * bf2f(x0_), u1 = bf2f(c1_) * bf2f(x1_), u2 = bf2f(c2_) * bf2f(x2_);
                y[e] = bf2f(b_) * (w0[e] * u0 + w1[e] * u1 + w2[e] * u2 + bb[e]); }
            v2u o; o.x = pk2(y[0], y[1]); o.y = pk2(y[2], y[3]); *(GAS v2u*)(YC + (size_t)row * 256 + c) = o; }
    }
}
__device__ __forceinline__ void fnet_fft_unit(Frame& F, int b, int jb) {
    int tid = threadIdx.x; asm volatile("" : "+v"(tid));
    const int w = tid >> 6, l = tid & 63, l15 = l & 15, lq = l >> 4;
    const bf16* P = (const bf16*)(F.ws + WS_P); bf16* YF = (bf16*)(F.ws + WS_YF);
    const bf16* A1g = (const bf16*)(F.ws + WS_FTAB); const bf16* W2g = (const bf16*)(F.ws + WS_FTAB + 32768); const float* TWg = (const float*)(F.ws + WS_FTAB + 40960);
    LAS unsigned char* B1 = F.lds; LAS unsigned char* A1 = F.lds + 69632;
#pragma unroll
    for (int i = 0; i < 4; ++i) { const int idx = tid + 512 * i, row = idx >> 4, ch = idx & 15; const v4u v = *(const GAS v4u*)(A1g + row * 128 + ch * 8); *(LAS v4u*)(A1 + row * 272 + ch * 16) = v; }
    { v4u z[8];
#pragma unroll
      for (int it = 0; it < 8; ++it) { const int pr = w * 8 + it, r = pr >> 1, ri = pr & 1; z[it] = *(const GAS v4u*)(P + (size_t)(b * SL + r + 32 * l) * NIN + 768 + ri * 256 + jb * 8); }
#pragma unroll
      for (int it = 0; it < 8; ++it) { const int pr = w * 8 + it, r = pr >> 1, ri = pr & 1; LAS unsigned char* d = B1 + (r * 8) * 272 + (ri * 64 + l) * 2;
          *(LAS unsigned short*)(d + 0 * 272) = (unsigned short)(z[it].x & 0xffffu); *(LAS unsigned short*)(d + 1 * 272) = (unsigned short)(z[it].x >> 16);
          *(LAS unsigned short*)(d + 2 * 272) = (unsigned short)(z[it].y & 0xffffu); *(LAS unsigned short*)(d + 3 * 272) = (unsigned short)(z[it].y >> 16);
          *(LAS unsigned short*)(d + 4 * 272) = (unsigned short)(z[it].z & 0xffffu); *(LAS unsigned short*)(d + 5 * 272) = (unsigned short)(z[it].z >> 16);
          *(LAS unsigned short*)(d + 6 * 272) = (unsigned short)(z[it].w & 0xffffu); *(LAS unsigned short*)(d + 7 * 272) = (unsigned short)(z[it].w >> 16); } }
    pg8::bf16x8 w2[2][2];
#pragma unroll
    for (int ab = 0; ab < 2; ++ab)
#pragma unroll
        for (int ks = 0; ks < 2; ++ks) w2[ab][ks] = *(const GAS pg8::bf16x8*)(W2g + (ab * 16 + l15) * 64 + ks * 32 + 8 * lq);
    __syncthreads();
    f32x4 acc[8][2];
#pragma unroll
    for (int mb = 0; mb < 8; ++mb) { acc[mb][0] = (f32x4){0.f, 0.f, 0.f, 0.f}; acc[mb][1] = (f32x4){0.f, 0.f, 0.f, 0.f}; }
#pragma unroll
    for (int ks = 0; ks < 4; ++ks) {
        const pg8::bf16x8 b0 = *(const LAS pg8::bf16x8*)(B1 + ((2 * w + 0) * 16 + l15) * 272 + ks * 64 + lq * 16);
        const pg8::bf16x8 b1 = *(const LAS pg8::bf16x8*)(B1 + ((2 * w + 1) * 16 + l15) * 272 + ks * 64 + lq * 16);
#pragma unroll
        for (int mb = 0; mb < 8; ++mb) { const pg8::bf16x8 af = *(const LAS pg8::bf16x8*)(A1 + (mb * 16 + l15) * 272 + ks * 64 + lq * 16);
            acc[mb][0] = __builtin_amdgcn_mfma_f32_16x16x32_bf16(af, b0, acc[mb][0], 0, 0, 0);
            acc[mb][1] = __builtin_amdgcn_mfma_f32_16x16x32_bf16(af, b1, acc[mb][1], 0, 0, 0); } }
    __syncthreads();
    LAS unsigned char* B2 = F.lds;
    { const int j = l & 7, rl = (l >> 3) & 1;
#pragma unroll
      for (int mbp = 0; mbp < 4; ++mbp)
#pragma unroll
        for (int nbl = 0; nbl < 2; ++nbl) { const int r = (2 * w + nbl) * 2 + rl;
#pragma unroll
            for (int i = 0; i < 4; ++i) { const int c = mbp * 16 + 4 * lq + i;
                const pg8::f32x2 t = *(const GAS pg8::f32x2*)(TWg + (c * 32 + r) * 2);
                const float ar = acc[mbp][nbl][i], ai = acc[mbp + 4][nbl][i];
                const unsigned pk = pk2(ar * t.x - ai * t.y, ar * t.y + ai * t.x);
                LAS unsigned char* d = B2 + (c * 8 + j) * 144 + r * 2;
                *(LAS unsigned short*)d = (unsigned short)(pk & 0xffffu); *(LAS unsigned short*)(d + 64) = (unsigned short)(pk >> 16); } } }
    __syncthreads();
    f32x4 y[4][2];
#pragma unroll
    for (int nbp = 0; nbp < 4; ++nbp) { y[nbp][0] = (f32x4){0.f, 0.f, 0.f, 0.f}; y[nbp][1] = (f32x4){0.f, 0.f, 0.f, 0.f}; }
#pragma unroll
    for (int nbp = 0; nbp < 4; ++nbp)
#pragma unroll
        for (int ks = 0; ks < 2; ++ks) { const pg8::bf16x8 af = *(const LAS pg8::bf16x8*)(B2 + ((4 * w + nbp) * 16 + l15) * 144 + ks * 64 + lq * 16);
            y[nbp][0] = __builtin_amdgcn_mfma_f32_16x16x32_bf16(af, w2[0][ks], y[nbp][0], 0, 0, 0);
            y[nbp][1] = __builtin_amdgcn_mfma_f32_16x16x32_bf16(af, w2[1][ks], y[nbp][1], 0, 0, 0); }
    constexpr float SC = 0.0027621358640099515f;
#pragma unroll
    for (int nbp = 0; nbp < 4; ++nbp)
#pragma unroll
        for (int ab = 0; ab < 2; ++ab) { const int c = (4 * w + nbp) * 2 + (lq >> 1), a = ab * 16 + l15, p = 64 * a + c;
            v2u o; o.x = pk2(y[nbp][ab][0] * SC, y[nbp][ab][1] * SC); o.y = pk2(y[nbp][ab][2] * SC, y[nbp][ab][3] * SC);
            *(GAS v2u*)(YF + (size_t)(b * SL + p) * 256 + jb * 8 + 4 * (lq & 1)) = o; }
    __syncthreads();
}
__device__ __forceinline__ void zt_phase(Frame& F, int l) {
    const bf16* P = (const bf16*)(F.ws + WS_P);
    LAS bf16* T = (LAS bf16*)(F.lds + F.wave * 16384);
    const int gw = F.vcu * NWAVES + F.wave, NGW = F.G * NWAVES;
    const int nitems = (l == 0 ? 256 : 0);
    for (int it = gw; it < nitems; it += NGW) {
        const bool lat = false; const int r = it;
        const int pb = r >> 3, cb = r & 7;
        const int row0 = (lat ? 0 : MLAT) + 64 * pb; const int L = lat ? SL : CL;
        const int b = lat ? (pb >> 5) : (pb >> 2); const int n0 = (64 * pb) & (L - 1);
        bf16* ZT = lat ? (bf16*)(F.ws + WS_ZT) : (bf16*)(F.ws + WS_ZTC);
#pragma unroll
        for (int i = 0; i < 8; ++i) { const int pos = 8 * i + (F.lane >> 3), ch = F.lane & 7;
            const v4u v = *(const GAS v4u*)(P + (size_t)(row0 + pos) * NIN + 768 + 64 * cb + 8 * ch);
            LAS unsigned* d = (LAS unsigned*)(T + pos * 66 + 8 * ch); d[0] = v.x; d[1] = v.y; d[2] = v.z; d[3] = v.w; }
        LDS_WAIT(); asm volatile("" ::: "memory");
        const int sn = cb >> 2;
#pragma unroll
        for (int j = 0; j < 8; ++j) { const int chl = 8 * j + (F.lane >> 3), pc = F.lane & 7;
            unsigned e[8];
#pragma unroll
            for (int q = 0; q < 8; ++q) e[q] = T[(8 * pc + q) * 66 + chl];
            v4u o; o.x = e[0] | (e[1] << 16); o.y = e[2] | (e[3] << 16); o.z = e[4] | (e[5] << 16); o.w = e[6] | (e[7] << 16);
            const int chg = 64 * (cb & 3) + chl;
            *(GAS v4u*)(ZT + ((size_t)(b * 256 + chg) * 2 + sn) * L + n0 + 8 * pc) = o; }
        LDS_WAIT(); asm volatile("" ::: "memory");
    }
}
__device__ __forceinline__ void ycat_norm_phase(Frame& F, int nrows) {
    bf16* Y = (bf16*)(F.ws + WS_YCAT); const bf16* YC = (const bf16*)F.out + (size_t)MT * 768; const bf16* YF = (const bf16*)(F.ws + WS_YF); const bf16* AT = (const bf16*)((const char*)F.out + OUT_ATT);
    const int gw = F.vcu * NWAVES + F.wave, NGW = F.G * NWAVES;
    constexpr int R = 2;
    for (int row0 = gw; row0 < nrows; row0 += R * NGW) {
        v4u a[R]; v2u c[R]; v2u f[R];
#pragma unroll
        for (int q = 0; q < R; ++q) { const int row = row0 + q * NGW; if (row < nrows) { a[q] = *(const GAS v4u*)(AT + (size_t)row * 512 + 8 * F.lane); c[q] = *(const GAS v2u*)(YC + (size_t)row * 256 + 4 * F.lane);
            f[q] = *(const GAS v2u*)(YF + (size_t)row * 256 + 4 * F.lane); } }
#pragma unroll
        for (int q = 0; q < R; ++q) { const int row = row0 + q * NGW; if (row < nrows) { bf16* yr = Y + (size_t)row * 1024;
            float av[8], fv[4], cv[4];
            fv[0] = bf2f(f[q].x & 0xffffu); fv[1] = bf2f(f[q].x >> 16); fv[2] = bf2f(f[q].y & 0xffffu); fv[3] = bf2f(f[q].y >> 16);
            av[0] = bf2f(a[q].x & 0xffffu); av[1] = bf2f(a[q].x >> 16); av[2] = bf2f(a[q].y & 0xffffu); av[3] = bf2f(a[q].y >> 16); av[4] = bf2f(a[q].z & 0xffffu); av[5] = bf2f(a[q].z >> 16); av[6] = bf2f(a[q].w & 0xffffu); av[7] = bf2f(a[q].w >> 16);
            cv[0] = bf2f(c[q].x & 0xffffu); cv[1] = bf2f(c[q].x >> 16); cv[2] = bf2f(c[q].y & 0xffffu); cv[3] = bf2f(c[q].y >> 16);
            float sa = 0.f, sf = 0.f, sc = 0.f;
#pragma unroll
            for (int e = 0; e < 8; ++e) sa += av[e] * av[e];
#pragma unroll
            for (int e = 0; e < 4; ++e) { sf += fv[e] * fv[e]; sc += cv[e] * cv[e]; }
            const float ra = 1.0f / sqrtf(wave_sum(sa) * (1.0f / 512.0f) + EPS), rf = 1.0f / sqrtf(wave_sum(sf) * (1.0f / 256.0f) + EPS), rc = 1.0f / sqrtf(wave_sum(sc) * (1.0f / 256.0f) + EPS);
            v4u oa; oa.x = pk2(av[0] * ra, av[1] * ra); oa.y = pk2(av[2] * ra, av[3] * ra); oa.z = pk2(av[4] * ra, av[5] * ra); oa.w = pk2(av[6] * ra, av[7] * ra);
            v2u of; of.x = pk2(fv[0] * rf, fv[1] * rf); of.y = pk2(fv[2] * rf, fv[3] * rf);
            v2u oc; oc.x = pk2(cv[0] * rc, cv[1] * rc); oc.y = pk2(cv[2] * rc, cv[3] * rc);
            *(GAS v4u*)(yr + 8 * F.lane) = oa; *(GAS v2u*)(yr + 512 + 4 * F.lane) = of; *(GAS v2u*)(yr + 768 + 4 * F.lane) = oc; } }
    }
}
__device__ __forceinline__ void ctx_combine_phase(Frame& F, const float* base, const float* gp_g, int gp_ofs, int gate_ofs, const float* gn_g, const float* gn_mod, int gn_ofs, int nsl) {
    const bf16* PART = (const bf16*)(F.ws + WS_CPART); bf16* XNp = (bf16*)(F.ws + WS_XN); float* SSXp = (float*)(F.ws + WS_SSX);
    const float* mod0 = (const float*)(F.ws + WS_MOD) + 8 * 6144;
    const int gw = F.vcu * NWAVES + F.wave, NGW = F.G * NWAVES;
    for (int row = gw; row < MCTX; row += NGW) {
        float ss = 0.f; bf16* xr = XNp + (size_t)(MLAT + row) * DM;
#pragma unroll
        for (int j = 0; j < 4; ++j) { const int c = 256 * j + 4 * F.lane; f32x4 x;
            if (base != nullptr) x = *(const f32x4*)(base + (size_t)row * DM + c);
            else { const v2u xw = *(const GAS v2u*)(xr + c); x[0] = bf2f(xw.x & 0xffffu); x[1] = bf2f(xw.x >> 16); x[2] = bf2f(xw.y & 0xffffu); x[3] = bf2f(xw.y >> 16);
                const f32x4 gp = *(const f32x4*)(gp_g + c) * (*(const f32x4*)(mod0 + gp_ofs + c) + 1.0f);
                x[0] = x[0] / gp[0]; x[1] = x[1] / gp[1]; x[2] = x[2] / gp[2]; x[3] = x[3] / gp[3]; }
            f32x4 s = {0.f, 0.f, 0.f, 0.f};
            for (int k = 0; k < nsl; ++k) { const v2u pw = *(const GAS v2u*)(PART + ((size_t)k * MCTX + row) * DM + c); s[0] += bf2f(pw.x & 0xffffu); s[1] += bf2f(pw.x >> 16); s[2] += bf2f(pw.y & 0xffffu); s[3] += bf2f(pw.y >> 16); }
            x = x + *(const f32x4*)(mod0 + gate_ofs + c) * s;
            ss += (x[0] * x[0] + x[1] * x[1]) + (x[2] * x[2] + x[3] * x[3]);
            const f32x4 h = x * (*(const f32x4*)(gn_g + c)) * (*(const f32x4*)(gn_mod + gn_ofs + c) + 1.0f);
            v2u ho; ho.x = pk2(h[0], h[1]); ho.y = pk2(h[2], h[3]); *(GAS v2u*)(xr + c) = ho; }
        ss = wave_sum(ss);
        if (F.lane < 16) SSXp[(size_t)(MLAT + row) * 16 + F.lane] = F.lane == 0 ? ss : 0.f;
    }
}
__device__ __forceinline__ void final_norm_phase(Frame& F, const bf16* xf, const float* g) {
    const int gw = F.vcu * NWAVES + F.wave, NGW = F.G * NWAVES;
    constexpr int R = 2;
    v2u w[R][4], wn[R][4];
#define FN_LOAD(W_, r0_) do { _Pragma("unroll") for (int q = 0; q < R; ++q) { const int row = (r0_) + q * NGW; if (row < MLAT) { \
        _Pragma("unroll") for (int j = 0; j < 4; ++j) W_[q][j] = *(const GAS v2u*)(xf + (size_t)row * DM + 256 * j + 4 * F.lane); } } } while (0)
    FN_LOAD(w, gw);
    for (int row0 = gw; row0 < MLAT; row0 += R * NGW) {
        FN_LOAD(wn, row0 + R * NGW);
#pragma unroll
        for (int q = 0; q < R; ++q) { const int row = row0 + q * NGW; if (row < MLAT) { float* orow = F.out + (size_t)row * DM;
            f32x4 v[4]; float ss = 0.f;
#pragma unroll
            for (int j = 0; j < 4; ++j) { v[j][0] = bf2f(w[q][j].x & 0xffffu); v[j][1] = bf2f(w[q][j].x >> 16); v[j][2] = bf2f(w[q][j].y & 0xffffu); v[j][3] = bf2f(w[q][j].y >> 16);
                ss += (v[j][0] * v[j][0] + v[j][1] * v[j][1]) + (v[j][2] * v[j][2] + v[j][3] * v[j][3]); }
            const float rstd = 1.0f / sqrtf(wave_sum(ss) * (1.0f / DM) + EPS);
#pragma unroll
            for (int j = 0; j < 4; ++j) { const int c = 256 * j + 4 * F.lane; const f32x4 gg = *(const f32x4*)(g + c); *(f32x4*)(orow + c) = (v[j] * rstd) * gg; } } }
#pragma unroll
        for (int q = 0; q < R; ++q)
#pragma unroll
            for (int j = 0; j < 4; ++j) w[q][j] = wn[q][j];
    }
#undef FN_LOAD
}
#ifndef PHMASK
#define PHMASK 0xFFFF
#endif
#define PHON(x) (((PHMASK) >> (x)) & 1)
#ifndef SUBMASK
#define SUBMASK 0xFF
#endif
#define SUBON(x) (rep_ == 0 || (((SUBMASK) >> (x)) & 1))
struct UpOrder : pg8::StaticOrder {
    typedef pg8::UnitUp UnitT; int nrows;
    __device__ __forceinline__ bool next(int i, pg8::UnitUp& u) const {
        if (!next_mn(i, u.pm, u.pn)) return false;
        u.kofs = 0; u.kofb = 0; u.nt = ntk; u.arow = 254 * u.pm - 1; u.nrows = nrows;
        return true;
    }
};

struct SliceOrder0 : pg8::StaticOrder {
    typedef pg8::Unit UnitT; int nsl;
    __device__ __forceinline__ bool next(int i, pg8::Unit& u) const {
        if (i == 0) { if (!next_mn(0, u.pm, u.pn)) return false; u.arow = u.pm * 256; u.kofs = 0; u.kofb = 0; u.nt = ntk; u.aux = 0; return true; }
        const int L = (i - 1) * G + c; if (L >= 32 * nsl) return false;
        const int t = L / nsl, s = L % nsl; u.pm = 64 + (t >> 2); u.pn = t & 3; u.arow = u.pm * 256; u.aux = s;
        if (nsl == 8) { u.kofs = (s < 6 ? 6 * s : 36 + 4 * (s - 6)) * 64; u.nt = s < 6 ? 6 : 4; } else { u.kofs = s * 256; u.nt = 4; }
        u.kofb = u.kofs; return true;
    }
};

struct QkvOrder {
    typedef pg8::Unit UnitT; int G, c, nq;
    __device__ __forceinline__ bool next(int i, pg8::Unit& u) const { const int L = i * G + c; if (L >= 288 + nq) return false;
        if (L < 288) { u.pm = L >> 2; u.pn = 3 + (L & 3); u.kofs = 384; u.nt = 4; } else { const int j = L - 288; u.pm = j / 3; u.pn = j % 3; u.kofs = 0; u.nt = 6; }
        u.kofb = 0; u.arow = u.pm * 256; return true; }
};

struct FnetOrder {
    typedef pg8::Unit UnitT; int G, c;
    __device__ __forceinline__ bool next(int i, pg8::Unit& u) const { const int L = i * G + c; if (L >= 256) return false;
        u.pm = (L >> 3) & 7; u.pn = L & 7; u.arow = u.pm * 256; u.kofs = (L >> 6) * 1024; u.kofb = u.kofs; u.nt = 16; return true; }
};

__global__ void __launch_bounds__(NWAVES * 64, 2) mk_fwd(Args args) {
    extern __shared__ __attribute__((aligned(16))) unsigned char lds[];
    Frame F;
    F.lds = (LAS unsigned char*)lds; F.ldsg = (char*)lds;
    F.MISC = (volatile LAS unsigned*)(F.lds + MISC_OFF);
    F.tid = threadIdx.x; F.lane = F.tid & 63; F.wave = __builtin_amdgcn_readfirstlane(F.tid >> 6);
    F.G = gridDim.x; F.bx = blockIdx.x; F.vcu = (F.G % 8 == 0) ? (F.bx % 8) * (F.G / 8) + F.bx / 8 : F.bx;
    F.ws = args.ws; F.out = args.out;
    for (int u = F.tid; u < (LDS_BYTES - LDSCTL_OFF) / 4; u += NWAVES * 64) ((LAS unsigned*)(F.lds + LDSCTL_OFF))[u] = 0u;
    __syncthreads();
    if (F.tid == 0) { LAS unsigned long long* T = (LAS unsigned long long*)(F.lds + PTR_OFF);
#pragma unroll
        for (int i = 0; i < 22; ++i) T[i] = (unsigned long long)args.in[i]; }
    __syncthreads();
    XcdBarrier bar; bar.bar = (unsigned*)(F.ws + WS_CTL) + CW_BAR; bar.x = 0; bar.st = nullptr;
    if (!MK_SPLIT) bar = xcd_barrier_post((unsigned*)(F.ws + WS_CTL) + CW_BAR, F.MISC + 8);

#define MOD ((float*)(ws + WS_MOD))
#define SSQ ((float*)(ws + WS_SSQ))
#define XN ((bf16*)(ws + WS_XN))
#define P ((bf16*)(ws + WS_P))
#define Qb ((bf16*)F.out)
#define Kb ((bf16*)(ws + WS_K))
#define Vb ((bf16*)(ws + WS_V))
#define YCAT ((bf16*)(ws + WS_YCAT))
#define ATTO ((bf16*)((char*)F.out + OUT_ATT))
#define ACT ((bf16*)(ws + WS_ACT))
#define XCTX ((bf16*)(ws + WS_XCTX))
#define XBL ((bf16*)F.out + (size_t)MLAT * DM)
#define XFIN ((bf16*)(ws + WS_XN))
    LAS unsigned char* ring = F.lds + RING_OFF;

    const int ph_lo = args.ph_lo, ph_hi = args.ph_hi;
#define PHASE(k) (ph_lo <= (k) && (k) < ph_hi)
#define SEAM(k) do { if (PHASE(k) && PHASE((k) + 1)) xcd_barrier(bar); } while (0)
#ifndef P0SUB
#define P0SUB 0xFF
#endif
#ifndef UPPROBE
#define UPPROBE 0
#endif
#ifndef RPT_PH
#define RPT_PH -1
#endif
#define RELANE() do { int t_ = threadIdx.x; asm volatile("" : "+v"(t_)); F.tid = t_; F.lane = t_ & 63; F.wave = __builtin_amdgcn_readfirstlane(t_ >> 6); } while (0)
    unsigned char* ws = F.ws;
    if (PHASE(0)) for (int rep_ = 0; rep_ < (((0) == RPT_PH) ? 2 : 1); ++rep_) { if (rep_) xcd_barrier(bar); RELANE(); if (PHON(0)) p0_prologue(F, rep_ ? P0SUB : 0xFF, 0, F.vcu * NWAVES + F.wave, F.G * NWAVES); }
    SEAM(0);
    for (int l = 0; l < 2; ++l) {
        const int pb = 1 + 9 * l;
        const int nMall = (l == 0) ? 72 : 64;
        if (PHASE(pb + 0)) for (int rep_ = 0; rep_ < (((pb + 0) == RPT_PH) ? 2 : 1); ++rep_) { if (rep_) xcd_barrier(bar); RELANE();
            if (l == 0 && (rep_ == 0 || (SUBMASK & 1))) { pg8::Gemm g{(const bf16*)(ws + WS_CST), (const bf16*)(ws + WS_WF), 2, 8, 256, 256}; pg8::StaticOrder S; S.init(2, 8, F.G, F.bx, 256);
                pg8::EpiFold E{(bf16*)(ws + WS_WIN), (unsigned)(WIN_STRIDE / 2)};
                pg8::gemm_phase(ring, g, S, E); RELANE(); }
            if (PHON(1) && l == 0 && (rep_ == 0 || (SUBMASK & 2))) norm_mod_phase(F, inptr(F, I_X), inptr(F, I_CTX), MT, inptr(F, I_N1G), MOD, 0, 1024, 16); }
        if (l == 0) SEAM(pb + 0);
        if (PHASE(pb + 1)) for (int rep_ = 0; rep_ < (((pb + 1) == RPT_PH) ? 2 : 1); ++rep_) { if (rep_) xcd_barrier(bar); RELANE();
            if (PHON(2)) { pg8::Gemm g{XN, (const bf16*)(ws + WS_WIN + l * WIN_STRIDE), 72, 8, 1024, 1024}; pg8::StaticOrder S; S.init(72, 8, F.G, F.bx, 1024);
                pg8::EpiWin E{P, NIN, SSQ, l == 1 ? (const float*)(ws + WS_SSX) : nullptr, (const float*)(ws + WS_PB) + 9 * 2048, (LAS float*)(F.lds + EPIX_OFF)};
                pg8::gemm_phase(ring, g, S, E);
                if (rep_ == 0) {
                    RELANE(); int nb = 576 - 2 * F.G; nb = nb < 0 ? 0 : (nb > F.G ? F.G : nb);
                    const bool all = (nb == F.G); if (all || F.bx >= nb) { const int rk = all ? F.bx : F.bx - nb, n = all ? F.G : F.G - nb;
                        if (l == 0) { p0_prologue(F, 0xFF, 1, rk * NWAVES + F.wave, n * NWAVES); bias_phase(F, 1, rk * NWAVES + F.wave, n * NWAVES); }
                        else bias_phase(F, 4, rk * NWAVES + F.wave, n * NWAVES); } } } }
        SEAM(pb + 1);
        if (PHASE(pb + 2)) for (int rep_ = 0; rep_ < (((pb + 2) == RPT_PH) ? 2 : 1); ++rep_) { if (rep_) xcd_barrier(bar); RELANE();
            if (PHON(3)) {
                if (SUBON(0)) { pg8::Gemm g{P, (const bf16*)(ws + WS_WQKV + l * WQKV_STRIDE), 72, 7, 384, NIN}; QkvOrder S; S.G = F.G; S.c = F.vcu; S.nq = 3 * nMall;
                  pg8::EpiQKV E{Qb, Kb, Vb, SSQ, (const float*)(ws + WS_ROPE), (const float*)(ws + WS_ROPE) + 1024, (LAS float*)(F.lds + EPIX_OFF)};
                  pg8::gemm_phase(ring, g, S, E); }
                if (SUBON(2)) qkv_rows_phase(F, l);
                if (SUBON(3)) zt_phase(F, l);
                } }
        SEAM(pb + 2);
        if (PHASE(pb + 3)) for (int rep_ = 0; rep_ < (((pb + 3) == RPT_PH) ? 2 : 1); ++rep_) { if (rep_) xcd_barrier(bar); RELANE();
            if (PHON(4)) {
                const int NU = 256 + (l == 0 ? 32 : 0);
                for (int u = F.vcu; u < NU; u += F.G) {
                    if (u < 256) { const int bh = u >> 3, qb = u & 7, b = bh >> 2, h = bh & 3; const long q0 = (long)b * SL + qb * 256;
                        att::attn_unit(Qb + q0 * 768 + 192 * h, Kb + 192 * h, Vb + 128 * h, ATTO + q0 * 512 + 128 * h, MLAT + CL * b, 4, SL * b, 36, F.ldsg);
                    } else { const int cu = u - 256, b = cu >> 2, h = cu & 3; const long q0 = MLAT + (long)CL * b;
                        att::attn_unit(Qb + q0 * 768 + 192 * h, Kb + 192 * h, Vb + 128 * h, ATTO + q0 * 512 + 128 * h, (int)q0, 4, 0, 4, F.ldsg); }
                }
                RELANE(); for (int u = F.vcu; u < 256; u += F.G) fnet_fft_unit(F, u >> 5, u & 31);
                RELANE();
                if (l == 0) { pg8::Gemm g{(const bf16*)(ws + WS_DFTC), (const bf16*)(ws + WS_ZTC), 1, 8, 512, 512}; pg8::StaticOrder S; S.init(1, 8, F.G, (F.bx + 128) % F.G, 512);
                  pg8::EpiFnet E{(bf16*)(ws + WS_YF), MLAT, CL, 0.0078125f, (unsigned)(MT * 256)};
                  pg8::gemm_phase(ring, g, S, E); } } }
        SEAM(pb + 3);
        if (PHASE(pb + 4)) for (int rep_ = 0; rep_ < (((pb + 4) == RPT_PH) ? 2 : 1); ++rep_) { if (rep_) xcd_barrier(bar); RELANE();
            if (PHON(5)) ycat_norm_phase(F, nMall * 256); }
        SEAM(pb + 4);
        if (PHASE(pb + 5)) for (int rep_ = 0; rep_ < (((pb + 5) == RPT_PH) ? 2 : 1); ++rep_) { if (rep_) xcd_barrier(bar); RELANE();
            if (PHON(6)) { pg8::Gemm g{YCAT, (const bf16*)(ws + WS_WOUT + l * WOUT_STRIDE), nMall, 4, 1024, 1024}; pg8::StaticOrder S; S.init(nMall, 4, F.G, F.bx, 1024);
                if (l == 0) { SliceOrder0 S0; S0.init(64, 4, F.G, F.bx, 1024); S0.nsl = 4; pg8::Gemm g0{YCAT, (const bf16*)(ws + WS_WOUT), 64, 4, 1024, 1024};
                    pg8::EpiRes<true> E{inptr(F, I_X), inptr(F, I_CTX), XN, MOD, 2048, nullptr, nullptr, 0, inptr(F, I_N2G), MOD, 4096, (float*)(ws + WS_SSX), rep_ ? 0.f : 1.f, (bf16*)(ws + WS_CPART)};
                    pg8::gemm_phase(ring, g0, S0, E);
                    RELANE(); { int nb = 128; nb = nb > F.G ? F.G : nb; const bool all = (nb == F.G); if (rep_ == 0 && (all || F.bx >= nb)) { const int rk = all ? F.bx : F.bx - nb, n = all ? F.G : F.G - nb; bias_phase(F, 2, rk * NWAVES + F.wave, n * NWAVES); } }
                    xcd_barrier(bar); RELANE();
                    ctx_combine_phase(F, inptr(F, I_CTX), nullptr, 0, 2048, inptr(F, I_N2G), MOD + 8 * 6144, 4096, 4); }
                else { pg8::EpiRes<false> E{nullptr, nullptr, XN, MOD + (size_t)9 * 6144, 2048, inptr(F, I_N1G) + DM, MOD + (size_t)9 * 6144, 1024, inptr(F, I_N2G) + DM, MOD + (size_t)9 * 6144, 4096, (float*)(ws + WS_SSX), rep_ ? 0.f : 1.f, nullptr};
                    pg8::gemm_phase(ring, g, S, E); } } }
        SEAM(pb + 5);
        if (PHASE(pb + 6)) for (int rep_ = 0; rep_ < (((pb + 6) == RPT_PH) ? 2 : 1); ++rep_) { if (rep_) xcd_barrier(bar); RELANE();
            }
        if (PHASE(pb + 7)) for (int rep_ = 0; rep_ < (((pb + 7) == RPT_PH) ? 2 : 1); ++rep_) { if (rep_) xcd_barrier(bar); RELANE();
            if (PHON(8)) { const int nrows = (l == 0) ? MT : MLAT; const int nM = (nrows + 253) / 254;
                pg8::Gemm g{XN, (const bf16*)(ws + WS_WUP + l * WUP_STRIDE), nM, 22, 1024, 1024}; UpOrder S; S.init(nM, 22, F.G, F.bx, 1024); S.nrows = nrows;
                pg8::EpiUp E{ACT, inptr(F, I_FCW) + (size_t)l * 3 * FF, inptr(F, I_FCB) + (size_t)l * FF, (LAS float*)(F.lds + EPIX_OFF), (const float*)(ws + WS_SSX), (const float*)(ws + WS_UB) + (size_t)l * 9 * 5632};
                pg8::gemm_phase(ring, g, S, E);
                if (l == 0 && rep_ == 0) {
                    RELANE(); int nb = nM * 22 - 6 * F.G; nb = nb < 0 ? 0 : (nb > F.G ? F.G : nb);
                    const bool all = (nb == F.G); if (all || F.bx >= nb) { const int rk = all ? F.bx : F.bx - nb, n = all ? F.G : F.G - nb; p0_prologue(F, 0xFF, 2, rk * NWAVES + F.wave, n * NWAVES); } } } }
        SEAM(pb + 7);
        if (PHASE(pb + 8)) for (int rep_ = 0; rep_ < (((pb + 8) == RPT_PH) ? 2 : 1); ++rep_) { if (rep_) xcd_barrier(bar); RELANE();
            if (PHON(6)) {
                if (l == 0) { pg8::Gemm g{ACT, (const bf16*)(ws + WS_WDOWN), 64, 4, FF, FF}; SliceOrder0 S; S.init(64, 4, F.G, F.bx, FF); S.nsl = 8;
                    pg8::EpiRes<false> E{nullptr, nullptr, XN, MOD, 5120, inptr(F, I_N2G), MOD, 4096, inptr(F, I_N1G) + DM, MOD + (size_t)9 * 6144, 1024, (float*)(ws + WS_SSX), rep_ ? 0.f : 1.f, (bf16*)(ws + WS_CPART)};
                    pg8::gemm_phase(ring, g, S, E);
                    xcd_barrier(bar); RELANE();
                    ctx_combine_phase(F, nullptr, inptr(F, I_N2G), 4096, 5120, inptr(F, I_N1G) + DM, MOD + (size_t)9 * 6144 + 8 * 6144, 1024, 8);
                } else { pg8::Gemm g{ACT, (const bf16*)(ws + WS_WDOWN + WDOWN_STRIDE), 64, 4, FF, FF}; pg8::StaticOrder S; S.init(64, 4, F.G, F.bx, FF);
                    pg8::EpiRes<false> E{nullptr, nullptr, XN, MOD + (size_t)9 * 6144, 5120, inptr(F, I_N2G) + DM, MOD + (size_t)9 * 6144, 4096, nullptr, nullptr, 0, nullptr, 1.f, nullptr};
                    pg8::gemm_phase(ring, g, S, E); } } }
        SEAM(pb + 8);
    }
    if (PHASE(NPH - 1)) for (int rep_ = 0; rep_ < (((NPH - 1) == RPT_PH) ? 2 : 1); ++rep_) { if (rep_) xcd_barrier(bar); RELANE(); if (PHON(10)) final_norm_phase(F, XN, inptr(F, I_FING)); }
#undef PHASE
#undef SEAM
#undef RELANE
#undef MOD
#undef SSQ
#undef XN
#undef P
#undef Qb
#undef Kb
#undef Vb
#undef YCAT
#undef ATTO
#undef ACT
#undef XCTX
#undef XBL
#undef XFIN
}

extern "C" void kernel_launch(void* const* d_in, const int* in_sizes, int n_in, void* d_out, int out_size, void* d_ws, size_t ws_size, hipStream_t stream) {
    static int grid = 0;
    if (grid == 0) {
        if (n_in != 22 || out_size != MLAT * DM || ws_size < WS_END) { fprintf(stderr, "kernel_launch: unexpected shapes (n_in %d out %d ws %zu)\n", n_in, out_size, ws_size); grid = -1; return; }
        int dev = 0, cus = 0;
        if (hipGetDevice(&dev) != hipSuccess || hipDeviceGetAttribute(&cus, hipDeviceAttributeMultiprocessorCount, dev) != hipSuccess) { grid = -1; return; }
        if (hipFuncSetAttribute((const void*)mk_fwd, hipFuncAttributeMaxDynamicSharedMemorySize, LDS_BYTES) != hipSuccess) { fprintf(stderr, "kernel_launch: hipFuncSetAttribute failed\n"); grid = -1; return; }
        int per_cu = 0;
        if (hipOccupancyMaxActiveBlocksPerMultiprocessor(&per_cu, (const void*)mk_fwd, NWAVES * 64, LDS_BYTES) != hipSuccess || per_cu < 1) fprintf(stderr, "kernel_launch: occupancy query says %d\n", per_cu);
        (void)hipGetLastError();
        grid = cus;
    }
    if (grid < 0) return;
    if (hipMemsetAsync((char*)d_ws + WS_CTL, 0, CTL_ZERO_BYTES, stream) != hipSuccess) return;
    Args a{};
    for (int i = 0; i < 22; ++i) a.in[i] = (const float*)d_in[i];
    a.out = (float*)d_out; a.ws = (unsigned char*)d_ws;
#if MK_SPLIT
    for (int ph = 0; ph < NPH; ++ph) { a.ph_lo = ph; a.ph_hi = ph + 1; hipLaunchKernelGGL(mk_fwd, dim3(grid), dim3(NWAVES * 64), LDS_BYTES, stream, a); }
#else
    a.ph_lo = 0; a.ph_hi = NPH;
    hipLaunchKernelGGL(mk_fwd, dim3(grid), dim3(NWAVES * 64), LDS_BYTES, stream, a);
#endif
    const hipError_t le = hipPeekAtLastError();
    if (le != hipSuccess) fprintf(stderr, "kernel_launch: launch failed: %s\n", hipGetErrorName(le));
}
```

Baseline: 1.432 ms.

## Widen input projection, restructure FNet FFT stage, and move bias work to idle phase

Extends the transposed input-projection weight to 2304 columns with an extra column block and a custom unit order, so the epilogue can remap the extra tile onto the Fourier-mixing columns. It also adds an MFMA-based first DFT stage in the FFT unit using a new precomputed table, stages twiddles in LDS, and swizzles the LDS layout to reduce bank conflicts. Bias precomputation is rewritten to stage the modulation vectors in LDS and process two rows per wave. The layer-0 weight prologue and bias work are moved from the input-GEMM tail into the attention/FFT phase, where they overlap with other work. The risk is extra GEMM tiles and more complex phase scheduling.

```diff
diff --git a/kernel.hip b/kernel.hip
--- a/kernel.hip
+++ b/kernel.hip
@@ -152,11 +152,11 @@
     __device__ __forceinline__ void prefetch(const Unit& u, int wid, int lane) const {
         if (ssx == nullptr) return;
         dma_ssx(ssx, u.arow, xb, wid, lane);
-        if (wid == 0) __builtin_amdgcn_global_load_lds((const unsigned*)(pb + (u.pm < 64 ? (u.pm >> 3) : 8) * 2048 + u.pn * BM + lane * 4), (PG8_LAS unsigned*)(xb + EX_BL), 16, 0, 0);
+        if (wid == 0) __builtin_amdgcn_global_load_lds((const unsigned*)(pb + (u.pm < 64 ? (u.pm >> 3) : 8) * 2304 + u.pn * BM + lane * 4), (PG8_LAS unsigned*)(xb + EX_BL), 16, 0, 0);
     }
     __device__ __forceinline__ void operator()(const f32x4 (&acc)[2][2][4][2], const Unit& u, int wr, int wc, int fr_in, int fq_in) const {
         int t_ = threadIdx.x; asm volatile("" : "+v"(t_)); const int fr = t_ & 15, fq = (t_ >> 4) & 3; (void)fr_in; (void)fq_in;
-        const int row0 = u.pm * BM + wr * 64 + fr; const int col0 = u.pn * BM + wc * 32 + 8 * fq; const int tc0 = wc * 32 + 8 * fq;
+        const int row0 = u.pm * BM + wr * 64 + fr; const int col0 = (u.pn == 8 ? 3 : u.pn) * BM + wc * 32 + 8 * fq; const int tc0 = wc * 32 + 8 * fq;
         const bool fused = ssx != nullptr;
         if (fused) { rs_from_ssx(xb, t_); asm volatile("s_waitcnt lgkmcnt(0)" ::: "memory"); __builtin_amdgcn_s_barrier(); asm volatile("" ::: "memory"); }
         f32x4 bv[2][2];
@@ -619,7 +619,8 @@
 constexpr size_t WS_MOD = 1 * MiB;
 constexpr size_t WS_ROPE = 1 * MiB + 512 * 1024;
 constexpr size_t WS_SSQ = 2 * MiB;
-constexpr size_t WS_WIN = 4 * MiB, WIN_STRIDE = (size_t)NIN * DM * 2;
+constexpr int NWIN = 2304;
+constexpr size_t WS_WIN = 53 * MiB, WIN_STRIDE = (size_t)NWIN * DM * 2;
 constexpr size_t WS_WQKV = 12 * MiB, WQKV_STRIDE = (size_t)1792 * 384 * 2;
 constexpr size_t WS_WOUT = 15 * MiB, WOUT_STRIDE = (size_t)DM * DM * 2;
 constexpr size_t WS_WUP = 19 * MiB, WUP_STRIDE = (size_t)NUP * DM * 2;
@@ -647,7 +648,7 @@
 constexpr size_t WS_UB = 253 * MiB;
 constexpr size_t WS_END = 254 * MiB;
 static_assert(WS_WQKV + 2 * WQKV_STRIDE <= WS_WOUT && WS_WOUT + 2 * WOUT_STRIDE <= WS_WUP && WS_WUP + 2 * WUP_STRIDE <= WS_WDOWN && WS_WDOWN + 2 * WDOWN_STRIDE <= WS_DFT, "weights map");
-static_assert(WS_SSQ + (size_t)MT * 80 <= WS_WIN && WS_XN + (size_t)MT * DM * 2 <= WS_P && WS_P + (size_t)MT * NIN * 2 <= WS_K && WS_K + (size_t)MT * 768 * 2 <= WS_V && WS_V + (size_t)MT * 512 * 2 <= WS_ZT, "activation map");
+static_assert(WS_WIN + 2 * WIN_STRIDE <= 68 * MiB && WS_SSQ + (size_t)MT * 80 <= 4 * MiB && WS_XN + (size_t)MT * DM * 2 <= WS_P && WS_P + (size_t)MT * NIN * 2 <= WS_K && WS_K + (size_t)MT * 768 * 2 <= WS_V && WS_V + (size_t)MT * 512 * 2 <= WS_ZT, "activation map");
 static_assert(WS_ACT + (size_t)MT * FF * 2 <= WS_V && WS_YC + (size_t)MT * 256 * 2 <= WS_P, "overlay map");
 constexpr int CW_BAR = 4096;
 
@@ -803,22 +804,24 @@
         for (int idx = F.tid; idx < 1024; idx += 512) { const int pos = idx >> 4, i = idx & 15; const float inv = powf(10000.0f, -(float)(2 * i) / 32.0f); const float ang = (float)pos * inv; RC[idx] = cosf(ang); RS[idx] = sinf(ang); }
     }
     LAS float* scr = (LAS float*)(F.lds + F.wave * 16384);
-    constexpr int I_WINA = 22 * 16, I_WINB = 24 * 16, I_PAD = 8, I_FOLD = 64, I_UQ = 6 * 24, I_UKV = 4 * 32, I_OUT = 16 * 32, I_UP = 16 * 176, I_DOWN = 44 * 32;
-    constexpr int PER_LAYER = I_WINA + I_WINB + I_PAD + I_FOLD + I_UQ + I_UKV + I_OUT + I_UP + I_DOWN;
-    constexpr int I_DFT = 224, I_DFTC = 256, I_CST = 512;
+    constexpr int I_WINA = 22 * 16, I_WINB = 24 * 16, I_WINC = 8 * 16, I_PAD = 8, I_FOLD = 64, I_UQ = 6 * 24, I_UKV = 4 * 32, I_OUT = 16 * 32, I_UP = 16 * 176, I_DOWN = 44 * 32;
+    constexpr int PER_LAYER = I_WINA + I_WINB + I_WINC + I_PAD + I_FOLD + I_UQ + I_UKV + I_OUT + I_UP + I_DOWN;
+    constexpr int I_DFT = 352, I_DFTC = 256, I_CST = 512;
     constexpr int NITEMS = 2 * PER_LAYER + I_DFT + I_DFTC + I_CST;
     for (int it = gw; it < NITEMS; it += NGW) {
         int r = it;
-        { int cat = 2; if (r < 2 * PER_LAYER) { const int q = r % PER_LAYER;
-              cat = q < I_WINA + I_WINB + I_PAD ? 1 : q < I_WINA + I_WINB + I_PAD + I_FOLD ? 3 : q < I_WINA + I_WINB + I_PAD + I_FOLD + I_UQ + I_UKV + I_OUT ? 4 : q < PER_LAYER - I_DOWN ? 5 : 6; }
+        { int cat = 2; bool early = false; if (r < 2 * PER_LAYER) { const int q = r % PER_LAYER;
+              constexpr int W0 = I_WINA + I_WINB + I_WINC + I_PAD; early = r < PER_LAYER && q >= W0 + I_FOLD && q < W0 + I_FOLD + I_UQ + I_UKV;
+              cat = q < W0 ? 1 : q < W0 + I_FOLD ? 3 : q < W0 + I_FOLD + I_UQ + I_UKV + I_OUT ? 4 : q < PER_LAYER - I_DOWN ? 5 : 6; }
           if (!((sub >> cat) & 1)) continue;
-          const int dcls = (r < 2 * PER_LAYER && cat >= 4) ? (r < PER_LAYER ? 1 : 2) : 0; if (dcls != defer) continue; }
+          const int dcls = (r < 2 * PER_LAYER && cat >= 4 && !early) ? ((r < PER_LAYER && cat < 6) ? 1 : 2) : 0; if (dcls != defer) continue; }
         if (r < 2 * PER_LAYER) {
             const int l = r / PER_LAYER; r -= l * PER_LAYER;
             bf16* WinT = (bf16*)(ws + WS_WIN + l * WIN_STRIDE);
             const float* win = inptr(F, I_WIN) + (size_t)l * 1024 * 1728;
             if (r < I_WINA) { const int kb = r / 22, nb = r % 22; tr_item(win, 1728, 64 * kb, 32 * nb, WinT, 1024, 32 * nb, nullptr, scr, F.lane); continue; } r -= I_WINA;
             if (r < I_WINB) { const int kb = r / 24, nb = r % 24; tr_item(win, 1728, 64 * kb, 960 + 32 * nb, WinT, 1024, 1280 + 32 * nb, nullptr, scr, F.lane); continue; } r -= I_WINB;
+            if (r < I_WINC) { const int kb = r / 8, nb = r % 8; tr_item(win, 1728, 64 * kb, 704 + 32 * nb, WinT, 1024, 2048 + 32 * nb, nullptr, scr, F.lane); continue; } r -= I_WINC;
             if (r < I_PAD) { const v4u z = {0u, 0u, 0u, 0u};
 #pragma unroll
                 for (int j = 0; j < 16; ++j) { const int q = j * 64 + F.lane; *(GAS v4u*)(WinT + (size_t)(704 + 8 * r + (q >> 7)) * 1024 + (q & 127) * 8) = z; } continue; } r -= I_PAD;
@@ -843,6 +846,9 @@
                 *(GAS unsigned*)(D + 2 * F.lane) = pk2(v[0], v[1]); continue; }
             if (r < 160) { const int a = r - 128, ro = F.lane >> 5, rr = F.lane & 31; const float x = (float)((a * rr) & 31) * (1.0f / 16.0f); const float v = ro ? -sinpif(x) : cospif(x);
                 *(GAS unsigned short*)((bf16*)(ws + WS_FTAB + 32768) + (size_t)a * 64 + F.lane) = (unsigned short)(pk2(v, 0.f) & 0xffffu); continue; }
+            if (r >= 224) { const int rr = r - 224, kb = rr >> 4, col = rr & 15, ri = col >> 3, k2 = 8 * kb + (col & 7);
+                const float x = (float)((k2 * F.lane) & 63) * (1.0f / 32.0f); const float v = ri ? sinpif(x) : cospif(x);
+                *(GAS unsigned short*)((bf16*)(ws + WS_FTAB + 65536) + (size_t)rr * 64 + F.lane) = (unsigned short)(pk2(v, 0.f) & 0xffffu); continue; }
             { const int c = r - 160; if (F.lane < 32) { const float x = (float)(c * F.lane) * (1.0f / 1024.0f); pg8::f32x2 t; t.x = cospif(x); t.y = sinpif(x);
                 *(GAS pg8::f32x2*)((float*)(ws + WS_FTAB + 40960) + (size_t)(c * 32 + F.lane) * 2) = t; } }
             continue; }
@@ -859,23 +865,32 @@
     }
 }
 
-__device__ __forceinline__ void bias_item(const bf16* WT, int n, const float* mod  , int shofs, float* out, int N, int lane) {
-    const v4u w0 = *(const GAS v4u*)(WT + (size_t)n * 1024 + 16 * lane), w1 = *(const GAS v4u*)(WT + (size_t)n * 1024 + 16 * lane + 8);
-    float wv[16];
-    wv[0] = bf2f(w0.x & 0xffffu); wv[1] = bf2f(w0.x >> 16); wv[2] = bf2f(w0.y & 0xffffu); wv[3] = bf2f(w0.y >> 16); wv[4] = bf2f(w0.z & 0xffffu); wv[5] = bf2f(w0.z >> 16); wv[6] = bf2f(w0.w & 0xffffu); wv[7] = bf2f(w0.w >> 16);
-    wv[8] = bf2f(w1.x & 0xffffu); wv[9] = bf2f(w1.x >> 16); wv[10] = bf2f(w1.y & 0xffffu); wv[11] = bf2f(w1.y >> 16); wv[12] = bf2f(w1.z & 0xffffu); wv[13] = bf2f(w1.z >> 16); wv[14] = bf2f(w1.w & 0xffffu); wv[15] = bf2f(w1.w >> 16);
-    for (int b = 0; b < 9; ++b) { const float* sh = mod + b * 6144 + shofs + 16 * lane; float a = 0.f;
-#pragma unroll
-        for (int q = 0; q < 4; ++q) { const f32x4 s = *(const f32x4*)(sh + 4 * q); a += (s[0] * wv[4 * q] + s[1] * wv[4 * q + 1]) + (s[2] * wv[4 * q + 2] + s[3] * wv[4 * q + 3]); }
-        a = wave_sum(a); if (lane == 0) out[(size_t)b * N + n] = a; }
+__device__ __forceinline__ void bias_section(Frame& F, const bf16* WT, int nrows, const float* mod, int shofs, float* out, int gw, int NGW) {
+    LAS float* SH = (LAS float*)F.lds;
+    __syncthreads();
+    for (int i = F.tid; i < 9 * 256; i += NWAVES * 64) { const int bb = i >> 8, k4 = i & 255; *(LAS f32x4*)(SH + bb * 1024 + 4 * k4) = *(const GAS f32x4*)(mod + bb * 6144 + shofs + 4 * k4); }
+    __syncthreads();
+    for (int n0 = gw; n0 < nrows; n0 += 2 * NGW) {
+        const int n1 = n0 + NGW; const bool two = n1 < nrows; const int n1c = two ? n1 : n0;
+        v2u w0[4], w1[4];
+#pragma unroll
+        for (int q = 0; q < 4; ++q) { w0[q] = *(const GAS v2u*)(WT + (size_t)n0 * 1024 + 256 * q + 4 * F.lane); w1[q] = *(const GAS v2u*)(WT + (size_t)n1c * 1024 + 256 * q + 4 * F.lane); }
+#pragma unroll 3
+        for (int bb = 0; bb < 9; ++bb) { float s0 = 0.f, s1 = 0.f;
+#pragma unroll
+            for (int q = 0; q < 4; ++q) { const f32x4 s = *(const LAS f32x4*)(SH + bb * 1024 + 256 * q + 4 * F.lane);
+                s0 += (s[0] * bf2f(w0[q].x & 0xffffu) + s[1] * bf2f(w0[q].x >> 16)) + (s[2] * bf2f(w0[q].y & 0xffffu) + s[3] * bf2f(w0[q].y >> 16));
+                s1 += (s[0] * bf2f(w1[q].x & 0xffffu) + s[1] * bf2f(w1[q].x >> 16)) + (s[2] * bf2f(w1[q].y & 0xffffu) + s[3] * bf2f(w1[q].y >> 16)); }
+            const float r0 = wave_sum(s0), r1 = wave_sum(s1);
+            if (F.lane == 0) { out[(size_t)bb * nrows + n0] = r0; if (two) out[(size_t)bb * nrows + n1] = r1; } }
+    }
+    __syncthreads();
 }
 __device__ __forceinline__ void bias_phase(Frame& F, int which, int gw, int NGW) {
     const float* MODp = (const float*)(F.ws + WS_MOD);
-    for (int it = gw; it < 2048 + 2 * 5632; it += NGW) {
-        if (!((which >> (it < 2048 ? 0 : it < 2048 + 5632 ? 1 : 2)) & 1)) continue;
-        if (it < 2048) bias_item((const bf16*)(F.ws + WS_WIN + WIN_STRIDE), it, MODp + 9 * 6144, 0, (float*)(F.ws + WS_PB) + 9 * 2048, 2048, F.lane);
-        else { const int q = it - 2048, l = q / 5632, n = q % 5632; bias_item((const bf16*)(F.ws + WS_WUP + l * WUP_STRIDE), n, MODp + l * 9 * 6144, 3072, (float*)(F.ws + WS_UB) + (size_t)l * 9 * 5632, 5632, F.lane); }
-    }
+    if (which & 1) bias_section(F, (const bf16*)(F.ws + WS_WIN + WIN_STRIDE), NWIN, MODp + 9 * 6144, 0, (float*)(F.ws + WS_PB) + 9 * NWIN, gw, NGW);
+    if (which & 2) bias_section(F, (const bf16*)(F.ws + WS_WUP), 5632, MODp, 3072, (float*)(F.ws + WS_UB), gw, NGW);
+    if (which & 4) bias_section(F, (const bf16*)(F.ws + WS_WUP + WUP_STRIDE), 5632, MODp + 9 * 6144, 3072, (float*)(F.ws + WS_UB) + (size_t)9 * 5632, gw, NGW);
 }
 
 __device__ __forceinline__ void norm_mod_phase(Frame& F, const float* src_lat, const float* src_ctx, int nrows, const float* g, const float* mod  , int shofs, int scofs, int skip) {
@@ -947,18 +962,30 @@
     const int w = tid >> 6, l = tid & 63, l15 = l & 15, lq = l >> 4;
     const bf16* P = (const bf16*)(F.ws + WS_P); bf16* YF = (bf16*)(F.ws + WS_YF);
     const bf16* A1g = (const bf16*)(F.ws + WS_FTAB); const bf16* W2g = (const bf16*)(F.ws + WS_FTAB + 32768); const float* TWg = (const float*)(F.ws + WS_FTAB + 40960);
-    LAS unsigned char* B1 = F.lds; LAS unsigned char* A1 = F.lds + 69632;
-#pragma unroll
-    for (int i = 0; i < 4; ++i) { const int idx = tid + 512 * i, row = idx >> 4, ch = idx & 15; const v4u v = *(const GAS v4u*)(A1g + row * 128 + ch * 8); *(LAS v4u*)(A1 + row * 272 + ch * 16) = v; }
-    { v4u z[8];
-#pragma unroll
-      for (int it = 0; it < 8; ++it) { const int pr = w * 8 + it, r = pr >> 1, ri = pr & 1; z[it] = *(const GAS v4u*)(P + (size_t)(b * SL + r + 32 * l) * NIN + 768 + ri * 256 + jb * 8); }
-#pragma unroll
-      for (int it = 0; it < 8; ++it) { const int pr = w * 8 + it, r = pr >> 1, ri = pr & 1; LAS unsigned char* d = B1 + (r * 8) * 272 + (ri * 64 + l) * 2;
-          *(LAS unsigned short*)(d + 0 * 272) = (unsigned short)(z[it].x & 0xffffu); *(LAS unsigned short*)(d + 1 * 272) = (unsigned short)(z[it].x >> 16);
-          *(LAS unsigned short*)(d + 2 * 272) = (unsigned short)(z[it].y & 0xffffu); *(LAS unsigned short*)(d + 3 * 272) = (unsigned short)(z[it].y >> 16);
-          *(LAS unsigned short*)(d + 4 * 272) = (unsigned short)(z[it].z & 0xffffu); *(LAS unsigned short*)(d + 5 * 272) = (unsigned short)(z[it].z >> 16);
-          *(LAS unsigned short*)(d + 6 * 272) = (unsigned short)(z[it].w & 0xffffu); *(LAS unsigned short*)(d + 7 * 272) = (unsigned short)(z[it].w >> 16); } }
+    LAS unsigned char* B1 = F.lds; LAS unsigned char* A1 = F.lds + 69632; LAS unsigned char* TW = F.lds + 104448;
+    {
+        const int g = jb >> 3, kb = jb & 7;
+        const bf16* CTg = (const bf16*)(F.ws + WS_FTAB + 65536) + kb * 1024;
+        const pg8::bf16x8 ct0 = *(const GAS pg8::bf16x8*)(CTg + l15 * 64 + 8 * lq), ct1 = *(const GAS pg8::bf16x8*)(CTg + l15 * 64 + 32 + 8 * lq);
+#pragma unroll
+        for (int i = 0; i < 4; ++i) { const int idx = tid + 512 * i, row = idx >> 4, ch = idx & 15; const v4u v = *(const GAS v4u*)(A1g + row * 128 + ch * 8); *(LAS v4u*)(A1 + row * 272 + ch * 16) = v; }
+#pragma unroll
+        for (int i = 0; i < 2; ++i) { const int idx = tid + 512 * i; const v4u v = *(const GAS v4u*)(TWg + idx * 4); *(LAS v4u*)(TW + idx * 16) = v; }
+#pragma unroll
+        for (int hb = 0; hb < 2; ++hb) {
+            pg8::bf16x8 uf[8][2];
+#pragma unroll
+            for (int q = 0; q < 8; ++q) { const int blk = w * 16 + hb * 8 + q; const bf16* src = P + (size_t)(b * SL + 16 * blk + l15) * NIN + 768 + 64 * g + 8 * lq;
+                uf[q][0] = *(const GAS pg8::bf16x8*)src; uf[q][1] = *(const GAS pg8::bf16x8*)(src + 32); }
+#pragma unroll
+            for (int q = 0; q < 8; ++q) { const int blk = w * 16 + hb * 8 + q;
+                f32x4 d = (f32x4){0.f, 0.f, 0.f, 0.f};
+                d = __builtin_amdgcn_mfma_f32_16x16x32_bf16(ct0, uf[q][0], d, 0, 0, 0); d = __builtin_amdgcn_mfma_f32_16x16x32_bf16(ct1, uf[q][1], d, 0, 0, 0);
+                const int r = 16 * (blk & 1) + l15, s = blk >> 1;
+                LAS unsigned char* dst = B1 + (32 * 4 * (lq & 1) + r) * 272 + (64 * (lq >> 1) + s) * 2;
+                const unsigned p01 = pk2(d[0], d[1]), p23 = pk2(d[2], d[3]);
+                *(LAS unsigned short*)(dst + 0 * 8704) = (unsigned short)(p01 & 0xffffu); *(LAS unsigned short*)(dst + 1 * 8704) = (unsigned short)(p01 >> 16);
+                *(LAS unsigned short*)(dst + 2 * 8704) = (unsigned short)(p23 & 0xffffu); *(LAS unsigned short*)(dst + 3 * 8704) = (unsigned short)(p23 >> 16); } } }
     pg8::bf16x8 w2[2][2];
 #pragma unroll
     for (int ab = 0; ab < 2; ++ab)
@@ -978,28 +1005,28 @@
             acc[mb][1] = __builtin_amdgcn_mfma_f32_16x16x32_bf16(af, b1, acc[mb][1], 0, 0, 0); } }
     __syncthreads();
     LAS unsigned char* B2 = F.lds;
-    { const int j = l & 7, rl = (l >> 3) & 1;
+    {
 #pragma unroll
       for (int mbp = 0; mbp < 4; ++mbp)
 #pragma unroll
-        for (int nbl = 0; nbl < 2; ++nbl) { const int r = (2 * w + nbl) * 2 + rl;
+        for (int nbl = 0; nbl < 2; ++nbl) { const int r = 16 * nbl + l15;
 #pragma unroll
             for (int i = 0; i < 4; ++i) { const int c = mbp * 16 + 4 * lq + i;
-                const pg8::f32x2 t = *(const GAS pg8::f32x2*)(TWg + (c * 32 + r) * 2);
+                const pg8::f32x2 t = *(const LAS pg8::f32x2*)(TW + (c * 32 + r) * 8);
                 const float ar = acc[mbp][nbl][i], ai = acc[mbp + 4][nbl][i];
                 const unsigned pk = pk2(ar * t.x - ai * t.y, ar * t.y + ai * t.x);
-                LAS unsigned char* d = B2 + (c * 8 + j) * 144 + r * 2;
-                *(LAS unsigned short*)d = (unsigned short)(pk & 0xffffu); *(LAS unsigned short*)(d + 64) = (unsigned short)(pk >> 16); } } }
+                LAS unsigned char* d = B2 + (c * 8 + w) * 144 + 2 * (l15 & 7);
+                *(LAS unsigned short*)(d + (((r >> 3) ^ (2 * lq)) * 16)) = (unsigned short)(pk & 0xffffu); *(LAS unsigned short*)(d + (((4 + (r >> 3)) ^ (2 * lq)) * 16)) = (unsigned short)(pk >> 16); } } }
     __syncthreads();
     f32x4 y[4][2];
 #pragma unroll
     for (int nbp = 0; nbp < 4; ++nbp) { y[nbp][0] = (f32x4){0.f, 0.f, 0.f, 0.f}; y[nbp][1] = (f32x4){0.f, 0.f, 0.f, 0.f}; }
 #pragma unroll
-    for (int nbp = 0; nbp < 4; ++nbp)
-#pragma unroll
-        for (int ks = 0; ks < 2; ++ks) { const pg8::bf16x8 af = *(const LAS pg8::bf16x8*)(B2 + ((4 * w + nbp) * 16 + l15) * 144 + ks * 64 + lq * 16);
+    for (int nbp = 0; nbp < 4; ++nbp) { const int sw = 2 * ((2 * w + (nbp >> 1)) & 3);
+#pragma unroll
+        for (int ks = 0; ks < 2; ++ks) { const pg8::bf16x8 af = *(const LAS pg8::bf16x8*)(B2 + ((4 * w + nbp) * 16 + l15) * 144 + (((ks * 4 + lq) ^ sw) * 16));
             y[nbp][0] = __builtin_amdgcn_mfma_f32_16x16x32_bf16(af, w2[0][ks], y[nbp][0], 0, 0, 0);
-            y[nbp][1] = __builtin_amdgcn_mfma_f32_16x16x32_bf16(af, w2[1][ks], y[nbp][1], 0, 0, 0); }
+            y[nbp][1] = __builtin_amdgcn_mfma_f32_16x16x32_bf16(af, w2[1][ks], y[nbp][1], 0, 0, 0); } }
     constexpr float SC = 0.0027621358640099515f;
 #pragma unroll
     for (int nbp = 0; nbp < 4; ++nbp)
@@ -1146,6 +1173,16 @@
         u.kofb = 0; u.arow = u.pm * 256; return true; }
 };
 
+struct WinOrder {
+    typedef pg8::Unit UnitT; pg8::StaticOrder S; int G, c, l;
+    __device__ __forceinline__ void init(int G_, int c_, int l_) { S.init(64, 7, G_, c_, 1024); G = G_; c = c_; l = l_; }
+    __device__ __forceinline__ bool next(int i, pg8::Unit& u) const {
+        int pm, pn;
+        if (S.next_mn(i, pm, pn)) { u.pm = pm; u.pn = pn < 3 ? pn : (pn == 3 ? 8 : pn + 1); }
+        else { const long L = (long)i * G + c - 448; const int nctx = (l == 0) ? 64 : 16; if (L < 0 || L >= nctx) return false;
+            if (l == 0) { u.pm = 64 + (int)(L >> 3); u.pn = (int)(L & 7); } else { u.pm = 64 + (int)(L >> 1); u.pn = 1 + (int)(L & 1); } }
+        u.arow = u.pm * 256; u.kofs = 0; u.kofb = 0; u.nt = 16; u.aux = 0; return true; }
+};
 struct FnetOrder {
     typedef pg8::Unit UnitT; int G, c;
     __device__ __forceinline__ bool next(int i, pg8::Unit& u) const { const int L = i * G + c; if (L >= 256) return false;
@@ -1185,6 +1222,12 @@
     LAS unsigned char* ring = F.lds + RING_OFF;
 
     const int ph_lo = args.ph_lo, ph_hi = args.ph_hi;
+#ifndef FFT_RPT
+#define FFT_RPT 1
+#endif
+#ifndef FILL_RPT
+#define FILL_RPT 1
+#endif
 #define PHASE(k) (ph_lo <= (k) && (k) < ph_hi)
 #define SEAM(k) do { if (PHASE(k) && PHASE((k) + 1)) xcd_barrier(bar); } while (0)
 #ifndef P0SUB
@@ -1210,14 +1253,13 @@
             if (PHON(1) && l == 0 && (rep_ == 0 || (SUBMASK & 2))) norm_mod_phase(F, inptr(F, I_X), inptr(F, I_CTX), MT, inptr(F, I_N1G), MOD, 0, 1024, 16); }
         if (l == 0) SEAM(pb + 0);
         if (PHASE(pb + 1)) for (int rep_ = 0; rep_ < (((pb + 1) == RPT_PH) ? 2 : 1); ++rep_) { if (rep_) xcd_barrier(bar); RELANE();
-            if (PHON(2)) { pg8::Gemm g{XN, (const bf16*)(ws + WS_WIN + l * WIN_STRIDE), 72, 8, 1024, 1024}; pg8::StaticOrder S; S.init(72, 8, F.G, F.bx, 1024);
-                pg8::EpiWin E{P, NIN, SSQ, l == 1 ? (const float*)(ws + WS_SSX) : nullptr, (const float*)(ws + WS_PB) + 9 * 2048, (LAS float*)(F.lds + EPIX_OFF)};
+            if (PHON(2)) { pg8::Gemm g{XN, (const bf16*)(ws + WS_WIN + l * WIN_STRIDE), 72, 9, 1024, 1024}; WinOrder S; S.init(F.G, F.bx, l);
+                pg8::EpiWin E{P, NIN, SSQ, l == 1 ? (const float*)(ws + WS_SSX) : nullptr, (const float*)(ws + WS_PB) + 9 * NWIN, (LAS float*)(F.lds + EPIX_OFF)};
                 pg8::gemm_phase(ring, g, S, E);
-                if (rep_ == 0) {
-                    RELANE(); int nb = 576 - 2 * F.G; nb = nb < 0 ? 0 : (nb > F.G ? F.G : nb);
+                if (rep_ == 0 && l == 1) {
+                    RELANE(); int nb = 464 - F.G; nb = nb < 0 ? 0 : (nb > F.G ? F.G : nb);
                     const bool all = (nb == F.G); if (all || F.bx >= nb) { const int rk = all ? F.bx : F.bx - nb, n = all ? F.G : F.G - nb;
-                        if (l == 0) { p0_prologue(F, 0xFF, 1, rk * NWAVES + F.wave, n * NWAVES); bias_phase(F, 1, rk * NWAVES + F.wave, n * NWAVES); }
-                        else bias_phase(F, 4, rk * NWAVES + F.wave, n * NWAVES); } } } }
+                        bias_phase(F, 4, rk * NWAVES + F.wave, n * NWAVES); } } } }
         SEAM(pb + 1);
         if (PHASE(pb + 2)) for (int rep_ = 0; rep_ < (((pb + 2) == RPT_PH) ? 2 : 1); ++rep_) { if (rep_) xcd_barrier(bar); RELANE();
             if (PHON(3)) {
@@ -1237,11 +1279,14 @@
                     } else { const int cu = u - 256, b = cu >> 2, h = cu & 3; const long q0 = MLAT + (long)CL * b;
                         att::attn_unit(Qb + q0 * 768 + 192 * h, Kb + 192 * h, Vb + 128 * h, ATTO + q0 * 512 + 128 * h, (int)q0, 4, 0, 4, F.ldsg); }
                 }
-                RELANE(); for (int u = F.vcu; u < 256; u += F.G) fnet_fft_unit(F, u >> 5, u & 31);
+                RELANE(); for (int rp_ = 0; rp_ < FFT_RPT; ++rp_) for (int u = F.vcu; u < 256; u += F.G) fnet_fft_unit(F, u >> 5, u & 31);
                 RELANE();
                 if (l == 0) { pg8::Gemm g{(const bf16*)(ws + WS_DFTC), (const bf16*)(ws + WS_ZTC), 1, 8, 512, 512}; pg8::StaticOrder S; S.init(1, 8, F.G, (F.bx + 128) % F.G, 512);
                   pg8::EpiFnet E{(bf16*)(ws + WS_YF), MLAT, CL, 0.0078125f, (unsigned)(MT * 256)};
-                  pg8::gemm_phase(ring, g, S, E); } } }
+                  pg8::gemm_phase(ring, g, S, E); }
+                if (l == 0 && rep_ == 0) {
+                    RELANE(); const bool all = F.G <= 32; if (all || F.vcu >= 32) { const int rk = all ? F.vcu : F.vcu - 32, n = all ? F.G : F.G - 32;
+                        for (int fr_ = 0; fr_ < FILL_RPT; ++fr_) { p0_prologue(F, 0xFF, 1, rk * NWAVES + F.wave, n * NWAVES); bias_phase(F, 1, rk * NWAVES + F.wave, n * NWAVES); } } } } }
         SEAM(pb + 3);
         if (PHASE(pb + 4)) for (int rep_ = 0; rep_ < (((pb + 4) == RPT_PH) ? 2 : 1); ++rep_) { if (rep_) xcd_barrier(bar); RELANE();
             if (PHON(5)) ycat_norm_phase(F, nMall * 256); }
```

New measurement: 1.389 ms. 3.0% less time.
